# Performance work log

Measured on AMD Instinct MI355X. Metric: run time of the kernel, lower is better.

## Reference

```python
"""One inference step of a 4-layer hybrid causal decoder (YOCO-style dual path).

Layers 0..N_A_LAYERS-1 : S5 complex-diagonal state-space mixer followed by GELU + GLU.
Layers N_A_LAYERS..DEPTH-1 : dilated sliding-window attention. Three head groups use the
  (window, dilation) pairs (128,1), (512,4), (2048,16) with ALiBi. Their outputs are merged per head
  slot, weighted by softmax denominators. Every such layer reads ONE shared K/V computed from the
  RMSNorm'd residual stream after the last SSM layer, including its second FFN.
Every layer: macaron pair of half-step SwiGLU FFNs around its token mixer, pre-RMSNorm before every
sub-layer, plain residual adds; one final RMSNorm.

Inputs
  x_prompt      (BATCH, SEQ, D_MODEL)        new sequences, positions 0..SEQ-1
  x_sample      (DEC_BATCH, DEC_SEQ, D_MODEL) new tokens at positions PAST_LEN..PAST_LEN+DEC_SEQ-1
  state_ssm_re, state_ssm_im  (N_A_LAYERS, DEC_BATCH, N_SSM_GROUPS, SSM_STATE)  complex SSM state
  cache_kv_w128  (DEC_BATCH, min(128, PAST_LEN), 2, HEADS_PER_GROUP, HEAD_DIM)  last rows of [k, v]
  cache_kv_w512  (DEC_BATCH, min(512, PAST_LEN), 2, HEADS_PER_GROUP, HEAD_DIM)
  cache_kv_w2048 (DEC_BATCH, min(2048, PAST_LEN), 2, HEADS_PER_GROUP, HEAD_DIM)
  followed by the weights.
Returns the tuple
  (y_prompt       (BATCH, SEQ, D_MODEL),
   y_sample       (DEC_BATCH, DEC_SEQ, D_MODEL),
   ssm_re_prompt, ssm_im_prompt            (N_A_LAYERS, BATCH, N_SSM_GROUPS, SSM_STATE)  final states,
   kv_w128_prompt, kv_w512_prompt, kv_w2048_prompt  (BATCH, min(W, SEQ), 2, H, E)  last rows of k/v,
   ssm_re_sample, ssm_im_sample            (N_A_LAYERS, DEC_BATCH, N_SSM_GROUPS, SSM_STATE)  updated states,
   kv_w128_sample, kv_w512_sample, kv_w2048_sample  (DEC_BATCH, DEC_SEQ, 2, H, E)  new k/v rows)
"""
import math
import jax, jax.numpy as jnp
from jax import lax

D_MODEL = 1024
BATCH = 8
SEQ = 2048
DEPTH = 4
DEC_BATCH = 32
DEC_SEQ = 1
PAST_LEN = 8192

N_A_LAYERS = DEPTH // 2
N_B_LAYERS = DEPTH - N_A_LAYERS
SSM_GROUP = 16
N_SSM_GROUPS = D_MODEL // SSM_GROUP
SSM_STATE = 64
DT_MIN = 1e-3
DT_MAX = 1e-1
DIL_WINDOWS = (128, 512, 2048)
DIL_RATES = (1, 4, 16)
N_DIL = 3
HEADS_PER_GROUP = 8
HEAD_DIM = 64
ATTN_WIDTH = HEADS_PER_GROUP * HEAD_DIM
D_FF = 2816
EPS = 1e-6
NEG = -1e30


def _rmsnorm(x, g):
    xf = x.astype(jnp.float32)
    y = xf * lax.rsqrt(jnp.mean(xf * xf, axis=-1, keepdims=True) + EPS)
    return (y * g.astype(jnp.float32)).astype(x.dtype)


def _swiglu(x, w_in, w_out):
    hcat = x @ w_in
    return (jax.nn.silu(hcat[..., :D_FF]) * hcat[..., D_FF:]) @ w_out


def _alibi_slopes():
    n = N_DIL * HEADS_PER_GROUP
    s = jnp.exp2(-8.0 * jnp.arange(1, n + 1, dtype=jnp.float32) / n)
    return s.reshape(N_DIL, HEADS_PER_GROUP)


def _cmul_combine(e1, e2):
    a1r, a1i, b1r, b1i = e1
    a2r, a2i, b2r, b2i = e2
    return (a2r * a1r - a2i * a1i,
            a2r * a1i + a2i * a1r,
            a2r * b1r - a2i * b1i + b2r,
            a2r * b1i + a2i * b1r + b2i)


def _s5_mixer(u, s0_re, s0_im, log_dt, lam_re, lam_im, b_re, b_im, c_re, c_im, d_skip, glu_w, glu_b):
    f32 = jnp.float32
    bn, t_len, _ = u.shape
    ug = u.astype(f32).reshape(bn, t_len, N_SSM_GROUPS, SSM_GROUP)
    dt = jnp.exp(log_dt.astype(f32))[:, None]
    lr = lam_re.astype(f32)
    li = lam_im.astype(f32)
    mag = jnp.exp(lr * dt)
    ar = mag * jnp.cos(li * dt)
    ai = mag * jnp.sin(li * dt)
    den = lr * lr + li * li
    cr = ((ar - 1.0) * lr + ai * li) / den
    ci = (ai * lr - (ar - 1.0) * li) / den
    br = b_re.astype(f32)
    bi = b_im.astype(f32)
    bbr = cr[..., None] * br - ci[..., None] * bi
    bbi = cr[..., None] * bi + ci[..., None] * br
    bu_r = jnp.einsum('btgh,gph->tbgp', ug, bbr)
    bu_i = jnp.einsum('btgh,gph->tbgp', ug, bbi)
    if s0_re is not None:
        s0r = s0_re.astype(f32)
        s0i = s0_im.astype(f32)
        bu_r = bu_r.at[0].add(ar * s0r - ai * s0i)
        bu_i = bu_i.at[0].add(ar * s0i + ai * s0r)
    a_r = jnp.broadcast_to(ar, (t_len, 1) + ar.shape)
    a_i = jnp.broadcast_to(ai, (t_len, 1) + ai.shape)
    _, _, xr, xi = lax.associative_scan(_cmul_combine, (a_r, a_i, bu_r, bu_i), axis=0)
    y = (jnp.einsum('tbgp,ghp->btgh', xr, c_re.astype(f32))
         - jnp.einsum('tbgp,ghp->btgh', xi, c_im.astype(f32))
         + d_skip.astype(f32) * ug)
    act = jax.nn.gelu(y.reshape(bn, t_len, D_MODEL))
    z = act @ glu_w + glu_b
    out = z[..., :D_MODEL] * jax.nn.sigmoid(z[..., D_MODEL:])
    return out, xr[-1], xi[-1]


def _to_strided(t, n_res, nb, r_len, dil):
    bn, s_len = t.shape[:2]
    rest = t.shape[2:]
    pad_rest = [(0, 0)] * len(rest)
    t = jnp.pad(t, [(0, 0), (0, n_res * dil - s_len)] + pad_rest)
    t = jnp.moveaxis(t.reshape((bn, n_res, dil) + rest), 2, 1)
    t = jnp.pad(t, [(0, 0), (0, 0), (0, nb * r_len - n_res)] + pad_rest)
    return t.reshape((bn, dil, nb, r_len) + rest)


def _from_strided(t, s_len, n_res):
    bn, dil, nb, r_len = t.shape[:4]
    rest = t.shape[4:]
    t = t.reshape((bn, dil, nb * r_len) + rest)[:, :, :n_res]
    t = jnp.moveaxis(t, 1, 2)
    return t.reshape((bn, n_res * dil) + rest)[:, :s_len]


def _dilated_attn_prompt(q, k, v, dil, window, slopes):
    f32 = jnp.float32
    bn, s_len, n_h, e = q.shape
    r_len = window // dil
    n_res = -(-s_len // dil)
    nb = -(-n_res // r_len)
    qs = _to_strided(q.astype(f32), n_res, nb, r_len, dil)
    ks = _to_strided(k.astype(f32), n_res, nb, r_len, dil)
    vs = _to_strided(v.astype(f32), n_res, nb, r_len, dil)

    def with_prev(t):
        prev = jnp.pad(t, [(0, 0), (0, 0), (1, 0)] + [(0, 0)] * 3)[:, :, :-1]
        return jnp.concatenate([prev, t], axis=3)

    kb = with_prev(ks)
    vb = with_prev(vs)
    s = jnp.einsum('bdnqhe,bdnkhe->bdnqhk', qs, kb) * (e ** -0.5)
    qi = jnp.arange(r_len)[:, None]
    kj = jnp.arange(2 * r_len)[None, :]
    diff = r_len + qi - kj
    kidx = (jnp.arange(nb)[:, None, None] - 1) * r_len + kj[None]
    valid = (diff >= 0) & (diff <= r_len) & (kidx >= 0)
    bias = -slopes[None, :, None] * (dil * diff).astype(f32)[:, None, :]
    s = jnp.where(valid[:, :, None, :], s + bias, NEG)
    m = jnp.max(s, axis=-1)
    p = jnp.exp(s - m[..., None])
    l = jnp.sum(p, axis=-1)
    acc = jnp.einsum('bdnqhk,bdnkhe->bdnqhe', p, vb)
    return (_from_strided(acc, s_len, n_res), _from_strided(m, s_len, n_res),
            _from_strided(l, s_len, n_res))


def _dilated_attn_sample(q, k_new, v_new, k_buf, v_buf, dil, window, slopes):
    f32 = jnp.float32
    e = q.shape[-1]
    t_len = q.shape[1]
    lb = k_buf.shape[1]
    r_len = window // dil
    kc = jnp.concatenate([k_buf.astype(f32), k_new.astype(f32)], axis=1)
    vc = jnp.concatenate([v_buf.astype(f32), v_new.astype(f32)], axis=1)
    ti = jnp.arange(t_len)[:, None]
    kk = jnp.arange(r_len + 1)[None, :]
    idx = lb + ti - kk * dil
    valid = idx >= 0
    idxc = jnp.maximum(idx, 0)
    kg = kc[:, idxc]
    vg = vc[:, idxc]
    s = jnp.einsum('bthe,btkhe->bthk', q.astype(f32), kg) * (e ** -0.5)
    bias = -slopes[:, None] * (dil * kk).astype(f32)
    s = jnp.where(valid[:, None, :], s + bias, NEG)
    m = jnp.max(s, axis=-1)
    p = jnp.exp(s - m[..., None])
    l = jnp.sum(p, axis=-1)
    acc = jnp.einsum('bthk,btkhe->bthe', p, vg)
    return acc, m, l


def _dilated_mixer(u, kv_groups, kv_bufs, w_q, w_o):
    bn, t_len, _ = u.shape
    q = (u @ w_q).reshape(bn, t_len, N_DIL, HEADS_PER_GROUP, HEAD_DIM)
    slopes = _alibi_slopes()
    accs, ms, ls = [], [], []
    for g in range(N_DIL):
        k = kv_groups[g][:, :, 0]
        v = kv_groups[g][:, :, 1]
        if kv_bufs is None:
            acc, m, l = _dilated_attn_prompt(q[:, :, g], k, v, DIL_RATES[g], DIL_WINDOWS[g], slopes[g])
        else:
            acc, m, l = _dilated_attn_sample(q[:, :, g], k, v, kv_bufs[g][:, :, 0], kv_bufs[g][:, :, 1],
                                             DIL_RATES[g], DIL_WINDOWS[g], slopes[g])
        accs.append(acc)
        ms.append(m)
        ls.append(l)
    m_all = jnp.stack(ms)
    l_all = jnp.stack(ls)
    acc_all = jnp.stack(accs)
    w = jnp.exp(m_all - jnp.max(m_all, axis=0, keepdims=True))
    den = jnp.sum(w * l_all, axis=0)
    merged = jnp.sum(w[..., None] * acc_all, axis=0) / den[..., None]
    return merged.reshape(bn, t_len, ATTN_WIDTH) @ w_o


def _trunk(x, ssm_re0, ssm_im0, kv_bufs, weights):
    (norm_ffn1, ffn1_w_in, ffn1_w_out, norm_mix, norm_ffn2, ffn2_w_in, ffn2_w_out, norm_kv, norm_final,
     ssm_log_dt, ssm_lambda_re, ssm_lambda_im, ssm_b_re, ssm_b_im, ssm_c_re, ssm_c_im, ssm_d, glu_w, glu_b,
     attn_w_q, attn_w_kv, attn_w_o) = weights
    bn, t_len, _ = x.shape
    h = x
    ssm_re, ssm_im = [], []
    kv_groups = None
    for layer in range(DEPTH):
        if layer == N_A_LAYERS:
            kv = (_rmsnorm(h, norm_kv) @ attn_w_kv).reshape(bn, t_len, N_DIL, 2, HEADS_PER_GROUP, HEAD_DIM)
            kv_groups = [kv[:, :, g] for g in range(N_DIL)]
        h = h + (0.5 * _swiglu(_rmsnorm(h, norm_ffn1[layer]), ffn1_w_in[layer], ffn1_w_out[layer])).astype(h.dtype)
        u = _rmsnorm(h, norm_mix[layer])
        if layer < N_A_LAYERS:
            s0r = None if ssm_re0 is None else ssm_re0[layer]
            s0i = None if ssm_im0 is None else ssm_im0[layer]
            mix, sr, si = _s5_mixer(u, s0r, s0i, ssm_log_dt[layer], ssm_lambda_re[layer], ssm_lambda_im[layer],
                                    ssm_b_re[layer], ssm_b_im[layer], ssm_c_re[layer], ssm_c_im[layer],
                                    ssm_d[layer], glu_w[layer], glu_b[layer])
            ssm_re.append(sr)
            ssm_im.append(si)
        else:
            b = layer - N_A_LAYERS
            mix = _dilated_mixer(u, kv_groups, kv_bufs, attn_w_q[b], attn_w_o[b])
        h = h + mix.astype(h.dtype)
        h = h + (0.5 * _swiglu(_rmsnorm(h, norm_ffn2[layer]), ffn2_w_in[layer], ffn2_w_out[layer])).astype(h.dtype)
    return _rmsnorm(h, norm_final), jnp.stack(ssm_re), jnp.stack(ssm_im), kv_groups


def setup_inputs(seed: int = 0) -> dict:
    key = jax.random.key(seed)
    ks = jax.random.split(key, 32)
    f32 = jnp.float32
    nrm = lambda k, shape, s: jax.random.normal(k, shape, f32) * s
    out = {}
    out['x_prompt'] = nrm(ks[0], (BATCH, SEQ, D_MODEL), 1.0)
    out['x_sample'] = nrm(ks[1], (DEC_BATCH, DEC_SEQ, D_MODEL), 1.0)
    out['state_ssm_re'] = nrm(ks[2], (N_A_LAYERS, DEC_BATCH, N_SSM_GROUPS, SSM_STATE), 0.3)
    out['state_ssm_im'] = nrm(ks[3], (N_A_LAYERS, DEC_BATCH, N_SSM_GROUPS, SSM_STATE), 0.3)
    out['cache_kv_w128'] = nrm(ks[4], (DEC_BATCH, min(DIL_WINDOWS[0], PAST_LEN), 2, HEADS_PER_GROUP, HEAD_DIM), 1.0)
    out['cache_kv_w512'] = nrm(ks[5], (DEC_BATCH, min(DIL_WINDOWS[1], PAST_LEN), 2, HEADS_PER_GROUP, HEAD_DIM), 1.0)
    out['cache_kv_w2048'] = nrm(ks[6], (DEC_BATCH, min(DIL_WINDOWS[2], PAST_LEN), 2, HEADS_PER_GROUP, HEAD_DIM), 1.0)
    out['norm_ffn1'] = 1.0 + nrm(ks[7], (DEPTH, D_MODEL), 0.02)
    out['ffn1_w_in'] = nrm(ks[8], (DEPTH, D_MODEL, 2 * D_FF), D_MODEL ** -0.5)
    out['ffn1_w_out'] = nrm(ks[9], (DEPTH, D_FF, D_MODEL), D_FF ** -0.5)
    out['norm_mix'] = 1.0 + nrm(ks[10], (DEPTH, D_MODEL), 0.02)
    out['norm_ffn2'] = 1.0 + nrm(ks[11], (DEPTH, D_MODEL), 0.02)
    out['ffn2_w_in'] = nrm(ks[12], (DEPTH, D_MODEL, 2 * D_FF), D_MODEL ** -0.5)
    out['ffn2_w_out'] = nrm(ks[13], (DEPTH, D_FF, D_MODEL), D_FF ** -0.5)
    out['norm_kv'] = 1.0 + nrm(ks[14], (D_MODEL,), 0.02)
    out['norm_final'] = 1.0 + nrm(ks[15], (D_MODEL,), 0.02)
    out['ssm_log_dt'] = jax.random.uniform(ks[16], (N_A_LAYERS, N_SSM_GROUPS), f32,
                                           math.log(DT_MIN), math.log(DT_MAX))
    out['ssm_lambda_re'] = -0.5 + nrm(ks[17], (N_A_LAYERS, N_SSM_GROUPS, SSM_STATE), 0.01)
    out['ssm_lambda_im'] = (math.pi * jnp.arange(SSM_STATE, dtype=f32))[None, None, :] + nrm(
        ks[18], (N_A_LAYERS, N_SSM_GROUPS, SSM_STATE), 0.01)
    b_scale = (2.0 * SSM_GROUP) ** -0.5
    out['ssm_b_re'] = nrm(ks[19], (N_A_LAYERS, N_SSM_GROUPS, SSM_STATE, SSM_GROUP), b_scale)
    out['ssm_b_im'] = nrm(ks[20], (N_A_LAYERS, N_SSM_GROUPS, SSM_STATE, SSM_GROUP), b_scale)
    out['ssm_c_re'] = nrm(ks[21], (N_A_LAYERS, N_SSM_GROUPS, SSM_GROUP, SSM_STATE), 0.5)
    out['ssm_c_im'] = nrm(ks[22], (N_A_LAYERS, N_SSM_GROUPS, SSM_GROUP, SSM_STATE), 0.5)
    out['ssm_d'] = nrm(ks[23], (N_A_LAYERS, N_SSM_GROUPS, SSM_GROUP), 1.0)
    out['glu_w'] = nrm(ks[24], (N_A_LAYERS, D_MODEL, 2 * D_MODEL), D_MODEL ** -0.5)
    out['glu_b'] = nrm(ks[25], (N_A_LAYERS, 2 * D_MODEL), 0.01)
    out['attn_w_q'] = nrm(ks[26], (N_B_LAYERS, D_MODEL, N_DIL * ATTN_WIDTH), D_MODEL ** -0.5)
    out['attn_w_kv'] = nrm(ks[27], (D_MODEL, N_DIL * 2 * ATTN_WIDTH), D_MODEL ** -0.5)
    out['attn_w_o'] = nrm(ks[28], (N_B_LAYERS, ATTN_WIDTH, D_MODEL), ATTN_WIDTH ** -0.5)
    return out


def reference(x_prompt, x_sample, state_ssm_re, state_ssm_im, cache_kv_w128, cache_kv_w512, cache_kv_w2048,
              norm_ffn1, ffn1_w_in, ffn1_w_out, norm_mix, norm_ffn2, ffn2_w_in, ffn2_w_out, norm_kv, norm_final,
              ssm_log_dt, ssm_lambda_re, ssm_lambda_im, ssm_b_re, ssm_b_im, ssm_c_re, ssm_c_im, ssm_d,
              glu_w, glu_b, attn_w_q, attn_w_kv, attn_w_o):
    weights = (norm_ffn1, ffn1_w_in, ffn1_w_out, norm_mix, norm_ffn2, ffn2_w_in, ffn2_w_out, norm_kv, norm_final,
               ssm_log_dt, ssm_lambda_re, ssm_lambda_im, ssm_b_re, ssm_b_im, ssm_c_re, ssm_c_im, ssm_d,
               glu_w, glu_b, attn_w_q, attn_w_kv, attn_w_o)
    y_prompt, ssm_re_p, ssm_im_p, kv_p = _trunk(x_prompt, None, None, None, weights)
    y_sample, ssm_re_s, ssm_im_s, kv_s = _trunk(x_sample, state_ssm_re, state_ssm_im,
                                                 (cache_kv_w128, cache_kv_w512, cache_kv_w2048), weights)
    s_len = x_prompt.shape[1]
    kv128_p = kv_p[0][:, s_len - min(DIL_WINDOWS[0], s_len):]
    kv512_p = kv_p[1][:, s_len - min(DIL_WINDOWS[1], s_len):]
    kv2048_p = kv_p[2][:, s_len - min(DIL_WINDOWS[2], s_len):]
    return (y_prompt, y_sample, ssm_re_p, ssm_im_p, kv128_p, kv512_p, kv2048_p,
            ssm_re_s, ssm_im_s, kv_s[0], kv_s[1], kv_s[2])
```

## Files before the change

kernel.hip:

```cpp
#include <hip/hip_runtime.h>
#include <hip/hip_cooperative_groups.h>
#include <cstdio>
namespace cg = cooperative_groups;

#define LAS __attribute__((address_space(3)))
typedef short s16x4 __attribute__((ext_vector_type(4)));
typedef float f32x2 __attribute__((ext_vector_type(2)));
typedef float f32x16 __attribute__((ext_vector_type(16)));
typedef unsigned u32x2 __attribute__((ext_vector_type(2)));
typedef __bf16 bf16x2_t __attribute__((ext_vector_type(2)));

namespace pg8 {
#define PG8_LAS __attribute__((address_space(3)))
typedef unsigned short bf16_t;
typedef short bf16x8 __attribute__((ext_vector_type(8)));
typedef float f32x4 __attribute__((ext_vector_type(4)));
typedef unsigned u32x4 __attribute__((ext_vector_type(4)));
constexpr int BM = 256, BK = 64, HALF = 128, HTB = HALF * BK * 2  , STAGE_BYTES = 8 * HTB, NXCD = 8, WGM = 8;

__host__ __device__ __forceinline__ int lds_byte(int r, int c) { const int st = (r >> 4) * 2 + (c >> 5), rr = r & 15, cc = c & 31, ob = rr * 64 + cc * 2; return st * 1024 + (ob ^ (((ob >> 9) & 1) << 5)); }
__host__ __device__ __forceinline__ void stage_rc(int b, int& R, int& C) { const int st = b / 1024, sb = b % 1024, swz = sb ^ (((sb >> 9) & 1) << 5); R = (st >> 1) * 16 + swz / 64; C = (st & 1) * 32 + (swz % 64) / 2; }
__host__ __device__ __forceinline__ int perm32(int rho) { const int n = rho >> 4, i = rho & 15; return 8 * (i >> 2) + 4 * n + (i & 3); }

struct Unit { int pm, pn; };
struct Gemm { const bf16_t* A; const bf16_t* Bt; int M, N, K; };

struct StaticOrder {
    int nM, nN, nwg, G, c;
    __host__ __device__ void init(int M, int N, int G_, int c_) { nM = M / BM; nN = N / BM; nwg = nM * nN; G = G_; c = c_; }
    __host__ __device__ bool next(int i, Unit& u) const {
        const long L = (long)i * G + c; if (L >= nwg) return false;
        int wgid = (int)L; { const int q = nwg / NXCD, r = nwg % NXCD, xcd = wgid % NXCD, off = wgid / NXCD; wgid = (xcd < r ? xcd * (q + 1) : r * (q + 1) + (xcd - r) * q) + off; }
        const int nig = WGM * nN, gid = wgid / nig, fm = gid * WGM, gsz = (nM - fm) < WGM ? (nM - fm) : WGM;
        u.pm = fm + ((wgid % nig) % gsz); u.pn = (wgid % nig) / gsz; return true;
    }
    __device__ __forceinline__ void a_ready(const Unit&) const {}
    __device__ __forceinline__ void done(const Unit&) const {}
};
template <class Epi, class Sched>
__device__ __forceinline__ void gemm_phase(PG8_LAS unsigned char* lds, const Gemm g, const Sched& S, const Epi& E) {
    const int tid = threadIdx.x, wid = __builtin_amdgcn_readfirstlane(tid >> 6), lane = tid & 63, wr = wid >> 2, wc = wid & 3, fr = lane & 15, fq = lane >> 4;
    const int K = g.K, nt = K / BK;
    unsigned voffA[2], voffB[2];
#pragma unroll
    for (int i = 0; i < 2; ++i) { int R, C; stage_rc(tid * 16 + i * 8192, R, C); const int Rb = Epi::PERM ? ((R & ~31) + perm32(R & 31)) : R;
        voffA[i] = (unsigned)(R * K + C) * 2u; voffB[i] = (unsigned)(Rb * K + C) * 2u; }
    const size_t kstep = (size_t)(BK * 2);
    const size_t hstep = (size_t)HALF * K * 2;
    const size_t tstep = 2 * hstep;
    const unsigned ldsw = (unsigned)wid * 1024u;
    const int aoff = lds_byte(wr * 64 + fr, fq * 8), boff = lds_byte(wc * 32 + fr, fq * 8);
#define PG8_SA(b, h) (((b) * 2 + (h)) * HTB)
#define PG8_SB(b, h) ((4 + (b) * 2 + (h)) * HTB)
#define PG8_STAGE(bufoff, gbase, voff) do { _Pragma("unroll") for (int _i = 0; _i < 2; ++_i) \
        __builtin_amdgcn_global_load_lds((const unsigned*)((const char*)(gbase) + (voff)[_i]), (PG8_LAS unsigned*)(lds + (bufoff) + ldsw + _i * 8192), 16, 0, 0); } while (0)
#define PG8_LDA(dst, b, h) do { _Pragma("unroll") for (int m = 0; m < 4; ++m) _Pragma("unroll") for (int k = 0; k < 2; ++k) dst[m][k] = *(const PG8_LAS bf16x8*)(lds + PG8_SA(b, h) + aoff + m * 2048 + k * 1024); } while (0)
#define PG8_LDB(dst, b, h) do { _Pragma("unroll") for (int n = 0; n < 2; ++n) _Pragma("unroll") for (int k = 0; k < 2; ++k) dst[n][k] = *(const PG8_LAS bf16x8*)(lds + PG8_SB(b, h) + boff + n * 2048 + k * 1024); } while (0)
#define PG8_MMA(ai, bj, At, Bt) do { __builtin_amdgcn_s_setprio(1); _Pragma("unroll") for (int m = 0; m < 4; ++m) _Pragma("unroll") for (int n = 0; n < 2; ++n) _Pragma("unroll") for (int k = 0; k < 2; ++k) \
        acc[ai][bj][m][n] = __builtin_amdgcn_mfma_f32_16x16x32_bf16(Bt[n][k], At[m][k], acc[ai][bj][m][n], 0, 0, 0); __builtin_amdgcn_s_setprio(0); } while (0)
#define PG8_WAIT_V(n) asm volatile("s_waitcnt vmcnt(" #n ")" ::: "memory")
#define PG8_WAIT_L(n) asm volatile("s_waitcnt lgkmcnt(" #n ")" ::: "memory")
#define PG8_BAR __builtin_amdgcn_s_barrier()
#define PG8_SCHED __builtin_amdgcn_sched_barrier(0)
    Unit cur, nxt; int ui = 0;
    if (!S.next(0, cur)) return;
    f32x4 acc[2][2][4][2];
#pragma unroll
    for (int a = 0; a < 2; ++a)
#pragma unroll
        for (int b = 0; b < 2; ++b)
#pragma unroll
            for (int m = 0; m < 4; ++m)
#pragma unroll
                for (int n = 0; n < 2; ++n) acc[a][b][m][n] = (f32x4){0.f, 0.f, 0.f, 0.f};
    bf16x8 At[4][2], B0[2][2], B1[2][2];
    const char* cA = (const char*)g.A + (size_t)cur.pm * tstep; const char* cB = (const char*)g.Bt + (size_t)cur.pn * tstep;
    S.a_ready(cur);
    PG8_STAGE(PG8_SB(0, 0), cB, voffB); PG8_STAGE(PG8_SA(0, 0), cA, voffA); PG8_STAGE(PG8_SB(0, 1), cB + hstep, voffB); PG8_STAGE(PG8_SA(0, 1), cA + hstep, voffA);
    if (wr == 1) PG8_BAR;
    PG8_WAIT_V(4); PG8_BAR;
    PG8_STAGE(PG8_SB(1, 0), cB + kstep, voffB); PG8_STAGE(PG8_SA(1, 0), cA + kstep, voffA); PG8_STAGE(PG8_SB(1, 1), cB + hstep + kstep, voffB);
    PG8_WAIT_V(6); PG8_BAR;
    for (;;) {
        const bool has_next = S.next(ui + 1, nxt);
        const char* nA = has_next ? (const char*)g.A + (size_t)nxt.pm * tstep : cA; const char* nB = has_next ? (const char*)g.Bt + (size_t)nxt.pn * tstep : cB;
        for (int t = 0; t < nt; t += 2) {
            const bool last = (t == nt - 2);
            const char* a1 = cA + (size_t)(t + 1) * kstep;
            const char* a2 = last ? nA : cA + (size_t)(t + 2) * kstep; const char* b2 = last ? nB : cB + (size_t)(t + 2) * kstep;
            const char* a3 = a2 + kstep; const char* b3 = b2 + kstep;
            if (last && has_next) S.a_ready(nxt);
            PG8_LDB(B0, 0, 0); PG8_SCHED; PG8_LDA(At, 0, 0); PG8_STAGE(PG8_SA(1, 1), a1 + hstep, voffA);
            PG8_WAIT_L(8); PG8_BAR; PG8_WAIT_L(0); PG8_MMA(0, 0, At, B0); PG8_BAR; PG8_SCHED;
            PG8_LDB(B1, 0, 1); PG8_STAGE(PG8_SB(0, 0), b2, voffB);
            PG8_BAR; PG8_WAIT_L(0); PG8_MMA(0, 1, At, B1); PG8_BAR;
            PG8_LDA(At, 0, 1); PG8_STAGE(PG8_SA(0, 0), a2, voffA);
            PG8_BAR; PG8_WAIT_L(0); PG8_MMA(1, 0, At, B0); PG8_BAR; PG8_SCHED;
            PG8_STAGE(PG8_SB(0, 1), b2 + hstep, voffB);
            PG8_WAIT_V(6); PG8_BAR; PG8_MMA(1, 1, At, B1); PG8_BAR;
            PG8_LDB(B0, 1, 0); PG8_SCHED; PG8_LDA(At, 1, 0); PG8_STAGE(PG8_SA(0, 1), a2 + hstep, voffA);
            PG8_WAIT_L(8); PG8_BAR; PG8_WAIT_L(0); PG8_MMA(0, 0, At, B0); PG8_BAR; PG8_SCHED;
            PG8_LDB(B1, 1, 1); PG8_STAGE(PG8_SB(1, 0), b3, voffB);
            PG8_BAR; PG8_WAIT_L(0); PG8_MMA(0, 1, At, B1); PG8_BAR;
            PG8_LDA(At, 1, 1); PG8_STAGE(PG8_SA(1, 0), a3, voffA);
            PG8_BAR; PG8_WAIT_L(0); PG8_MMA(1, 0, At, B0); PG8_BAR; PG8_SCHED;
            PG8_STAGE(PG8_SB(1, 1), b3 + hstep, voffB);
            PG8_WAIT_V(6); PG8_BAR; PG8_MMA(1, 1, At, B1); PG8_BAR;
        }
        if constexpr (!Epi::AFTER_DRAIN) { E(acc, cur, wr, wc, fr, fq); S.done(cur); }
        if (!has_next) break;
#pragma unroll
        for (int a = 0; a < 2; ++a)
#pragma unroll
            for (int b = 0; b < 2; ++b)
#pragma unroll
                for (int m = 0; m < 4; ++m)
#pragma unroll
                    for (int n = 0; n < 2; ++n) acc[a][b][m][n] = (f32x4){0.f, 0.f, 0.f, 0.f};
        cur = nxt; cA = nA; cB = nB; ++ui;
    }
    PG8_WAIT_V(0);
    if (wr == 0) PG8_BAR;
    PG8_BAR;
    if constexpr (Epi::AFTER_DRAIN) { E.fused(acc, cur, wr, wc, fr, fq, lds, wid, lane); S.done(cur); }
#undef PG8_SA
#undef PG8_SB
#undef PG8_STAGE
#undef PG8_LDA
#undef PG8_LDB
#undef PG8_MMA
#undef PG8_WAIT_V
#undef PG8_WAIT_L
#undef PG8_BAR
#undef PG8_SCHED
}
}

using pg8::bf16_t; using pg8::bf16x8; using pg8::f32x4; using pg8::u32x4;

constexpr int D = 1024, SEQ = 2048, NBATCH = 8, MP = NBATCH * SEQ, NSMP = 32, MT = MP + NSMP, FF = 2816, NKVC = 3072, NQC = 1536, AW = 512;
constexpr int NWAVES = 8, NTHREADS = 512;
constexpr float EPS = 1e-6f;
constexpr int SSQ_STRIDE = 16640;
constexpr size_t O_Y = 0, O_YS = (size_t)MP * D, O_SRP = O_YS + (size_t)NSMP * D, O_SIP = O_SRP + 65536, O_KV128 = O_SIP + 65536,
                 O_KV512 = O_KV128 + (size_t)8 * 128 * 1024, O_KV2048 = O_KV512 + (size_t)8 * 512 * 1024, O_SRS = O_KV2048 + (size_t)8 * 2048 * 1024,
                 O_SIS = O_SRS + 262144, O_KVS128 = O_SIS + 262144, O_KVS512 = O_KVS128 + 32768, O_KVS2048 = O_KVS512 + 32768, O_END = O_KVS2048 + 32768;
constexpr size_t al256(size_t x) { return (x + 255) & ~(size_t)255; }
constexpr size_t SZ_UP = (size_t)2 * FF * D * 2, SZ_DN = (size_t)D * FF * 2, SZ_GLU = (size_t)2 * D * D * 2, SZ_Q = (size_t)NQC * D * 2, SZ_KV = (size_t)NKVC * D * 2, SZ_O = (size_t)D * AW * 2;
constexpr size_t WS_CTL = 0, CTL_BYTES = 65536;
constexpr size_t WS_SSQ = CTL_BYTES;
constexpr size_t WS_WUP = al256(WS_SSQ + (size_t)13 * SSQ_STRIDE * 8);
constexpr size_t WS_WDN = WS_WUP + 8 * SZ_UP + SZ_KV;
constexpr size_t WS_WGLU = WS_WDN + 8 * SZ_DN;
constexpr size_t WS_WQ = WS_WGLU + 2 * SZ_GLU;
constexpr size_t WS_WO = WS_WQ + 2 * SZ_Q;
constexpr size_t WS_HB = WS_WO + 2 * SZ_O;
constexpr size_t WS_ACT = al256(WS_HB + (size_t)MT * D * 2);
constexpr size_t WS_GACT = al256(WS_ACT + (size_t)MT * FF * 2);
constexpr size_t WS_KVB = al256(WS_GACT + (size_t)MT * D * 2);
constexpr size_t WS_QB = al256(WS_KVB + (size_t)MT * NKVC * 2);
constexpr size_t WS_AO = al256(WS_QB + (size_t)MT * NQC * 2);
constexpr size_t WS_PO = al256(WS_AO + (size_t)MT * AW * 2);
constexpr size_t WS_PM = al256(WS_PO + (size_t)2 * MP * AW * 2);
constexpr size_t WS_PL = al256(WS_PM + (size_t)2 * MP * 8 * 4);
constexpr size_t WS_END = al256(WS_PL + (size_t)2 * MP * 8 * 4);
constexpr int LDS_BYTES = 163840;

struct Params { const float* in[29]; float* out; unsigned char* ws; };

#define LDS_WAIT() asm volatile("s_waitcnt lgkmcnt(0)" ::: "memory")
__device__ __forceinline__ unsigned pk_bf16(float lo, float hi) { f32x2 v = {lo, hi}; return __builtin_bit_cast(unsigned, __builtin_convertvector(v, bf16x2_t)); }
__device__ __forceinline__ float bf2f(unsigned short b) { return __uint_as_float(((unsigned)b) << 16); }
__device__ __forceinline__ unsigned short f2bf(float f) { return (unsigned short)(pk_bf16(f, 0.f) & 0xffffu); }
__device__ __forceinline__ void st_bf16x4(bf16_t* p, f32x4 v) { u32x2 w; w.x = pk_bf16(v[0], v[1]); w.y = pk_bf16(v[2], v[3]); *(u32x2*)p = w; }
__device__ __forceinline__ float sigm_f(float a) { return __builtin_amdgcn_rcpf(1.0f + __expf(-a)); }
__device__ __forceinline__ float silu_f(float a) { return a * sigm_f(a); }
__device__ __forceinline__ float gelu_tanh_f(float y) { return y * sigm_f(1.5957691216f * (y + 0.044715f * y * y * y)); }
typedef unsigned long long ssq_t;
__device__ __forceinline__ ssq_t ssq_fix(float ss) { return (ssq_t)(ss * 1048576.0f + 0.5f); }
__device__ __forceinline__ float rstd_of(const ssq_t* ssq, int row) { return 1.0f / sqrtf((float)ssq[row] * (1.0f / (1048576.0f * 1024.0f)) + EPS); }
__device__ __forceinline__ float wave_sum(float v) {
#pragma unroll
    for (int o = 1; o < 64; o <<= 1) v += __shfl_xor(v, o);
    return v;
}
__device__ __forceinline__ float wave_max(float v) {
#pragma unroll
    for (int o = 1; o < 64; o <<= 1) v = fmaxf(v, __shfl_xor(v, o));
    return v;
}
__device__ __forceinline__ int crow(int i, int h) { return (i & 3) + 8 * (i >> 2) + 4 * h; }

#define XB_TMO      128
#define XB_XCNT(j)  (256  + 64 * (j))
#define XB_XSUB(j)  (1280 + 64 * (j))
#define XB_XGEN(j)  (2304 + 64 * (j))
#define XB_TOP      3328
#define XB_TOPGEN   3392
#define XCD_BAR_WORDS 3456
#define XB_SPIN_CAP (1u << 18)

__device__ __forceinline__ unsigned xb_ld(unsigned* p)              { return __hip_atomic_load(p, __ATOMIC_RELAXED, __HIP_MEMORY_SCOPE_AGENT); }
__device__ __forceinline__ unsigned xb_add(unsigned* p, unsigned v) { return __hip_atomic_fetch_add(p, v, __ATOMIC_RELAXED, __HIP_MEMORY_SCOPE_AGENT); }
__device__ __forceinline__ unsigned xb_xcc_id() { return (unsigned)__builtin_amdgcn_s_getreg((3 << 11) | 20) & 0xFu; }
#define XB_SPIN(cond, bar) do { unsigned _sp = 0; while (cond) { __builtin_amdgcn_s_sleep(1); \
    if ((++_sp & 255u) == 0u) { if (xb_ld(&(bar)[XB_TMO])) break; if (_sp > XB_SPIN_CAP) { atomicAdd(&(bar)[XB_TMO], 1u); break; } } } } while (0)

struct XcdBarrier {
    unsigned* bar; unsigned x;
    volatile LAS unsigned* st;
};

__device__ __forceinline__ XcdBarrier xcd_barrier_post(unsigned* bar, volatile LAS unsigned* st) {
    XcdBarrier b; b.bar = bar; b.x = xb_xcc_id(); b.st = st;
    if (threadIdx.x == 0) (void)xb_add(&bar[XB_XCNT(b.x)], 1u);
    return b;
}
__device__ __forceinline__ void xcd_barrier_complete(unsigned* bar, unsigned x, unsigned& nloc, unsigned& nx) {
    const unsigned G = gridDim.x * gridDim.y * gridDim.z;
    unsigned sum, cnt, mine, sp = 0u;
    for (;;) {
        sum = 0u; cnt = 0u; mine = 0u;
#pragma unroll
        for (unsigned j = 0; j < 16; ++j) { const unsigned c = xb_ld(&bar[XB_XCNT(j)]); sum += c; cnt += (c > 0u) ? 1u : 0u; mine = (j == x) ? c : mine; }
        if (sum == G) break;
        __builtin_amdgcn_s_sleep(1);
        if ((++sp & 255u) == 0u) { if (xb_ld(&bar[XB_TMO])) break; if (sp > XB_SPIN_CAP) { atomicAdd(&bar[XB_TMO], 1u); break; } }
    }
    nloc = mine > 0u ? mine : 1u; nx = cnt > 0u ? cnt : 1u;
}

__device__ __forceinline__ void xcd_barrier(const XcdBarrier& b) {
    asm volatile("s_waitcnt vmcnt(0)" ::: "memory");
    __syncthreads();
    if (threadIdx.x == 0) {
        unsigned* bar = b.bar;
        __builtin_amdgcn_s_waitcnt(0);
        unsigned nloc = b.st[0], nx = b.st[1];
        if (nloc == 0u) { xcd_barrier_complete(bar, b.x, nloc, nx); b.st[0] = nloc; b.st[1] = nx; }
        const unsigned old = xb_add(&bar[XB_XSUB(b.x)], 1u);
        const unsigned gen = old / nloc;
        if (old + 1u == (gen + 1u) * nloc) {
            __builtin_amdgcn_fence(__ATOMIC_RELEASE, "agent");
            asm volatile("s_waitcnt vmcnt(0)" ::: "memory");
            const unsigned og = xb_add(&bar[XB_TOP], 1u);
            const unsigned tg = og / nx;
            if (og + 1u == (tg + 1u) * nx) xb_add(&bar[XB_TOPGEN], 1u);
            else XB_SPIN(xb_ld(&bar[XB_TOPGEN]) == tg, bar);
            __builtin_amdgcn_fence(__ATOMIC_ACQUIRE, "agent");
            xb_add(&bar[XB_XGEN(b.x)], 1u);
            asm volatile("s_waitcnt vmcnt(0)" ::: "memory");
        } else {
            XB_SPIN(xb_ld(&bar[XB_XGEN(b.x)]) == gen, bar);
            __builtin_amdgcn_fence(__ATOMIC_ACQUIRE, "agent");
            asm volatile("s_waitcnt vmcnt(0)" ::: "memory");
        }
    }
    __syncthreads();
}

enum { EP_UP = 0, EP_RES = 1, EP_GLU = 2, EP_Q = 3 };
struct Epi {
    static constexpr bool PERM = false, AFTER_DRAIN = false;
    int mode, nkv;
    const ssq_t* ssq_in;
    ssq_t* ssq_out;
    bf16_t* obf;
    bf16_t* kvb;
    float* h;
    const float* base_p;
    const float* base_s;
    const float* bias;
    float* out;
    float scale;

    __device__ __forceinline__ void el_up(int row, int fcol, f32x4 a, f32x4 b, float rs) const {
        f32x4 v;
#pragma unroll
        for (int j = 0; j < 4; ++j) v[j] = silu_f(a[j] * rs) * (b[j] * rs);
        st_bf16x4(obf + (size_t)row * FF + fcol, v);
    }
    __device__ __forceinline__ void el_kv(int row, int c, f32x4 a, float rs) const {
        const f32x4 v = a * rs;
        st_bf16x4(kvb + (size_t)row * NKVC + c, v);
        const int g = c >> 10, rem = c & 1023;
        if (row < MP) {
            const int b = row >> 11, t = row & 2047, Wg = 128 << (2 * g), t0 = SEQ - Wg;
            if (t >= t0) { float* o = out + (g == 0 ? O_KV128 : (g == 1 ? O_KV512 : O_KV2048)) + ((size_t)(b * Wg + t - t0)) * 1024 + rem; *(f32x4*)o = v; }
        } else {
            float* o = out + (g == 0 ? O_KVS128 : (g == 1 ? O_KVS512 : O_KVS2048)) + (size_t)(row - MP) * 1024 + rem; *(f32x4*)o = v;
        }
    }
    __device__ __forceinline__ float el_res(int row, int col, f32x4 a) const {
        const float* bp = (row < MP) ? base_p + (size_t)row * D + col : base_s + (size_t)(row - MP) * D + col;
        const f32x4 v = *(const f32x4*)bp + scale * a;
        *(f32x4*)(h + (size_t)row * D + col) = v;
        st_bf16x4(obf + (size_t)row * D + col, v);
        return (v[0] * v[0] + v[1] * v[1]) + (v[2] * v[2] + v[3] * v[3]);
    }
    __device__ __forceinline__ float el_glu(int row, int col, f32x4 a, f32x4 b) const {
        const f32x4 b1 = *(const f32x4*)(bias + col), b2 = *(const f32x4*)(bias + D + col);
        const f32x4 hv = *(const f32x4*)(h + (size_t)row * D + col);
        f32x4 v;
#pragma unroll
        for (int j = 0; j < 4; ++j) v[j] = hv[j] + (a[j] + b1[j]) * sigm_f(b[j] + b2[j]);
        *(f32x4*)(h + (size_t)row * D + col) = v;
        st_bf16x4(obf + (size_t)row * D + col, v);
        return (v[0] * v[0] + v[1] * v[1]) + (v[2] * v[2] + v[3] * v[3]);
    }
    __device__ __forceinline__ void el_q(int row, int c, f32x4 a, float rs) const {
        const f32x4 v = a * (rs * 0.125f);
        st_bf16x4(obf + (size_t)row * NQC + c, v);
    }
    __device__ __forceinline__ void ssq_add(int row, float ss, int fq) const {
        ss += __shfl_xor(ss, 16); ss += __shfl_xor(ss, 32);
        if (fq == 0) atomicAdd(ssq_out + row, ssq_fix(ss));
    }
    __device__ __forceinline__ void operator()(const f32x4 (&acc)[2][2][4][2], const pg8::Unit& u, int wr, int wc, int fr, int fq) const {
        const int row0 = u.pm * 256 + wr * 64 + fr;
        if (mode == EP_UP) {
            if (u.pn >= nkv) {
                const int f0 = (u.pn - nkv) * 128 + wc * 32 + 4 * fq;
#pragma unroll
                for (int ai = 0; ai < 2; ++ai)
#pragma unroll
                    for (int m = 0; m < 4; ++m) { const int row = row0 + ai * 128 + m * 16; const float rs = rstd_of(ssq_in, row);
#pragma unroll
                        for (int n = 0; n < 2; ++n) el_up(row, f0 + n * 16, acc[ai][0][m][n], acc[ai][1][m][n], rs); }
            } else {
                const int c0 = u.pn * 256 + wc * 32 + 4 * fq;
#pragma unroll
                for (int ai = 0; ai < 2; ++ai)
#pragma unroll
                    for (int m = 0; m < 4; ++m) { const int row = row0 + ai * 128 + m * 16; const float rs = rstd_of(ssq_in, row);
#pragma unroll
                        for (int bj = 0; bj < 2; ++bj)
#pragma unroll
                            for (int n = 0; n < 2; ++n) el_kv(row, c0 + bj * 128 + n * 16, acc[ai][bj][m][n], rs); }
            }
        } else if (mode == EP_RES) {
            const int c0 = u.pn * 256 + wc * 32 + 4 * fq;
#pragma unroll
            for (int ai = 0; ai < 2; ++ai)
#pragma unroll
                for (int m = 0; m < 4; ++m) { const int row = row0 + ai * 128 + m * 16; float ss = 0.f;
#pragma unroll
                    for (int bj = 0; bj < 2; ++bj)
#pragma unroll
                        for (int n = 0; n < 2; ++n) ss += el_res(row, c0 + bj * 128 + n * 16, acc[ai][bj][m][n]);
                    ssq_add(row, ss, fq); }
        } else if (mode == EP_GLU) {
            const int c0 = u.pn * 128 + wc * 32 + 4 * fq;
#pragma unroll
            for (int ai = 0; ai < 2; ++ai)
#pragma unroll
                for (int m = 0; m < 4; ++m) { const int row = row0 + ai * 128 + m * 16; float ss = 0.f;
#pragma unroll
                    for (int n = 0; n < 2; ++n) ss += el_glu(row, c0 + n * 16, acc[ai][0][m][n], acc[ai][1][m][n]);
                    ssq_add(row, ss, fq); }
        } else {
            const int c0 = u.pn * 256 + wc * 32 + 4 * fq;
#pragma unroll
            for (int ai = 0; ai < 2; ++ai)
#pragma unroll
                for (int m = 0; m < 4; ++m) { const int row = row0 + ai * 128 + m * 16; const float rs = rstd_of(ssq_in, row);
#pragma unroll
                    for (int bj = 0; bj < 2; ++bj)
#pragma unroll
                        for (int n = 0; n < 2; ++n) el_q(row, c0 + bj * 128 + n * 16, acc[ai][bj][m][n], rs); }
        }
    }
};

__device__ __forceinline__ void small_gemm(const Epi& E, const bf16_t* A  , const bf16_t* Bt, int K, int lane, int wave) {
    const int r16 = lane & 15, q4 = lane >> 4;
    int nitems;
    if (E.mode == EP_UP) nitems = 176 + E.nkv * 16; else if (E.mode == EP_Q) nitems = 96; else nitems = 64;
    for (int it = blockIdx.x + gridDim.x * wave; it < nitems; it += gridDim.x * NWAVES) {
        int n0 = 0, n1 = 0, ocol = 0; bool kvstrip = false;
        if (E.mode == EP_UP) {
            if (it < E.nkv * 16) { kvstrip = true; n0 = 16 * it; n1 = n0; ocol = n0; }
            else { const int p = it - E.nkv * 16, pnu = p >> 3, s = p & 7; n0 = E.nkv * 256 + pnu * 256 + 16 * s; n1 = n0 + 128; ocol = pnu * 128 + 16 * s; }
        } else if (E.mode == EP_GLU) { const int pn = it >> 3, s = it & 7; n0 = pn * 256 + 16 * s; n1 = n0 + 128; ocol = pn * 128 + 16 * s; }
        else { n0 = 16 * it; n1 = n0; ocol = n0; }
        const bf16_t* a0p = A + (size_t)r16 * K + 8 * q4; const bf16_t* a1p = a0p + (size_t)16 * K;
        const bf16_t* b0p = Bt + (size_t)(n0 + r16) * K + 8 * q4; const bf16_t* b1p = Bt + (size_t)(n1 + r16) * K + 8 * q4;
        f32x4 acc00 = {0.f, 0.f, 0.f, 0.f}, acc01 = acc00, acc10 = acc00, acc11 = acc00;
#pragma unroll 4
        for (int kk = 0; kk < K; kk += 32) {
            const bf16x8 a0 = *(const bf16x8*)(a0p + kk), a1 = *(const bf16x8*)(a1p + kk), b0 = *(const bf16x8*)(b0p + kk), b1 = *(const bf16x8*)(b1p + kk);
            acc00 = __builtin_amdgcn_mfma_f32_16x16x32_bf16(b0, a0, acc00, 0, 0, 0);
            acc01 = __builtin_amdgcn_mfma_f32_16x16x32_bf16(b0, a1, acc01, 0, 0, 0);
            acc10 = __builtin_amdgcn_mfma_f32_16x16x32_bf16(b1, a0, acc10, 0, 0, 0);
            acc11 = __builtin_amdgcn_mfma_f32_16x16x32_bf16(b1, a1, acc11, 0, 0, 0);
        }
        const int col = ocol + 4 * q4;
#pragma unroll
        for (int rt = 0; rt < 2; ++rt) {
            const int row = MP + 16 * rt + r16; const f32x4 va = rt ? acc01 : acc00, vb = rt ? acc11 : acc10;
            if (E.mode == EP_UP) { const float rs = rstd_of(E.ssq_in, row); if (kvstrip) E.el_kv(row, col, va, rs); else E.el_up(row, col, va, vb, rs); }
            else if (E.mode == EP_RES) { const float ss = E.el_res(row, col, va); E.ssq_add(row, ss, q4); }
            else if (E.mode == EP_GLU) { const float ss = E.el_glu(row, col, va, vb); E.ssq_add(row, ss, q4); }
            else { const float rs = rstd_of(E.ssq_in, row); E.el_q(row, col, va, rs); }
        }
    }
}

struct MatDesc { const float* W; const float* g; bf16_t* WT; int K, N, half; };
__device__ __forceinline__ bf16_t* wup_ptr(unsigned char* ws, int i) { return (bf16_t*)(ws + WS_WUP + (size_t)i * SZ_UP + (i >= 4 ? SZ_KV : 0)); }
__device__ __forceinline__ bf16_t* wkv_ptr(unsigned char* ws) { return (bf16_t*)(ws + WS_WUP + 4 * SZ_UP); }
__device__ __forceinline__ MatDesc mat_desc(const Params& P, int mi) {
    MatDesc d;
    if (mi < 8) { const int l = mi >> 1, f = mi & 1; d.W = P.in[f ? 12 : 8] + (size_t)l * D * 2 * FF; d.g = P.in[f ? 11 : 7] + l * D; d.WT = wup_ptr(P.ws, mi); d.K = D; d.N = 2 * FF; d.half = FF; }
    else if (mi < 16) { const int i = mi - 8, l = i >> 1, f = i & 1; d.W = P.in[f ? 13 : 9] + (size_t)l * FF * D; d.g = nullptr; d.WT = (bf16_t*)(P.ws + WS_WDN + (size_t)i * SZ_DN); d.K = FF; d.N = D; d.half = 0; }
    else if (mi < 18) { const int l = mi - 16; d.W = P.in[24] + (size_t)l * D * 2 * D; d.g = nullptr; d.WT = (bf16_t*)(P.ws + WS_WGLU + (size_t)l * SZ_GLU); d.K = D; d.N = 2 * D; d.half = D; }
    else if (mi < 20) { const int b = mi - 18; d.W = P.in[26] + (size_t)b * D * NQC; d.g = P.in[10] + (2 + b) * D; d.WT = (bf16_t*)(P.ws + WS_WQ + (size_t)b * SZ_Q); d.K = D; d.N = NQC; d.half = 0; }
    else if (mi == 20) { d.W = P.in[27]; d.g = P.in[14]; d.WT = wkv_ptr(P.ws); d.K = D; d.N = NKVC; d.half = 0; }
    else { const int b = mi - 21; d.W = P.in[28] + (size_t)b * AW * D; d.g = nullptr; d.WT = (bf16_t*)(P.ws + WS_WO + (size_t)b * SZ_O); d.K = AW; d.N = D; d.half = 0; }
    return d;
}
__device__ __forceinline__ void conv_item(const MatDesc& d, LAS float* scr, int item, int lane) {
    const int nblk = d.N / 32, kb = item / nblk, nb = item % nblk, k0 = 64 * kb, n0 = 32 * nb;
    int n0p = n0;
    if (d.half) { const int second = n0 >= d.half, m = second ? n0 - d.half : n0; n0p = 256 * (m >> 7) + (second ? 128 : 0) + (m & 127); }
#pragma unroll 8
    for (int i = 0; i < 32; ++i) { const int kk = 2 * i + (lane >> 5); float v = d.W[(size_t)(k0 + kk) * d.N + n0 + (lane & 31)]; if (d.g) v *= d.g[k0 + kk]; scr[kk * 33 + (lane & 31)] = v; }
    LDS_WAIT();
    const int c = lane & 7;
#pragma unroll
    for (int j = 0; j < 4; ++j) { const int n = (lane >> 3) + 8 * j; const LAS float* s = scr + (8 * c) * 33 + n;
        u32x4 o; o.x = pk_bf16(s[0 * 33], s[1 * 33]); o.y = pk_bf16(s[2 * 33], s[3 * 33]); o.z = pk_bf16(s[4 * 33], s[5 * 33]); o.w = pk_bf16(s[6 * 33], s[7 * 33]);
        *(u32x4*)(d.WT + (size_t)(n0p + n) * d.K + k0 + 8 * c) = o; }
    LDS_WAIT();
}
__device__ __forceinline__ void prologue(const Params& P, LAS unsigned char* lds, int lane, int wave) {
    LAS float* scr = (LAS float*)(lds + wave * 16384);
    const int gw = blockIdx.x * NWAVES + wave, NGW = gridDim.x * NWAVES;
    int rot = 0;
    for (int mi = 0; mi < 23; ++mi) {
        const MatDesc d = mat_desc(P, mi);
        const int nitems = (d.K / 64) * (d.N / 32);
        int first = gw - rot; if (first < 0) first += NGW;
        for (int it = first; it < nitems; it += NGW) conv_item(d, scr, it, lane);
        rot = (rot + nitems) % NGW;
    }
    bf16_t* HB = (bf16_t*)(P.ws + WS_HB); ssq_t* SSQ = (ssq_t*)(P.ws + WS_SSQ);
    for (int row = gw; row < MT; row += NGW) {
        const float* src = row < MP ? P.in[0] + (size_t)row * D : P.in[1] + (size_t)(row - MP) * D;
        float ss = 0.f;
#pragma unroll
        for (int j = 0; j < 4; ++j) { const f32x4 v = *(const f32x4*)(src + 4 * lane + 256 * j); ss += (v[0] * v[0] + v[1] * v[1]) + (v[2] * v[2] + v[3] * v[3]); st_bf16x4(HB + (size_t)row * D + 4 * lane + 256 * j, v); }
        ss = wave_sum(ss);
        if (lane == 0) SSQ[row] = ssq_fix(ss);
    }
    for (int i = blockIdx.x * NTHREADS + threadIdx.x; i < 12 * SSQ_STRIDE; i += gridDim.x * NTHREADS) SSQ[SSQ_STRIDE + i] = 0ull;
}
__device__ __forceinline__ void final_norm(const Params& P, int lane, int wave) {
    const int gw = blockIdx.x * NWAVES + wave, NGW = gridDim.x * NWAVES;
    const ssq_t* SSQ = (const ssq_t*)(P.ws + WS_SSQ) + 12 * SSQ_STRIDE; const float* g = P.in[15];
    for (int row = gw; row < MT; row += NGW) {
        const float rs = rstd_of(SSQ, row); float* hp = P.out + (size_t)row * D;
#pragma unroll
        for (int j = 0; j < 4; ++j) { const f32x4 v = *(const f32x4*)(hp + 4 * lane + 256 * j), gv = *(const f32x4*)(g + 4 * lane + 256 * j); *(f32x4*)(hp + 4 * lane + 256 * j) = v * rs * gv; }
    }
}

#define MFMA32(a, b, c) __builtin_amdgcn_mfma_f32_32x32x16_bf16((a), (b), (c), 0, 0, 0)
__device__ __forceinline__ bf16x8 pack8(float a0, float a1, float a2, float a3, float a4, float a5, float a6, float a7) {
    u32x4 w; w.x = pk_bf16(a0, a1); w.y = pk_bf16(a2, a3); w.z = pk_bf16(a4, a5); w.w = pk_bf16(a6, a7); return __builtin_bit_cast(bf16x8, w);
}
struct Disc { float ar, ai, cr, ci, a16r, a16i; };
__device__ __forceinline__ Disc ssm_disc(const Params& P, int lg, int p) {
    Disc d; const float dt = expf(P.in[16][lg]), lr = P.in[17][lg * 64 + p], li = P.in[18][lg * 64 + p];
    const float mag = expf(lr * dt), ang = li * dt; d.ar = mag * cosf(ang); d.ai = mag * sinf(ang);
    const float den = lr * lr + li * li; d.cr = ((d.ar - 1.0f) * lr + d.ai * li) / den; d.ci = (d.ai * lr - (d.ar - 1.0f) * li) / den;
    const float mag16 = expf(lr * dt * 16.0f), ang16 = ang * 16.0f; d.a16r = mag16 * cosf(ang16); d.a16i = mag16 * sinf(ang16);
    return d;
}
__device__ __forceinline__ void ssm_sample_item(const Params& P, int layer, int item, int lane, const ssq_t* SSQ) {
    const int b = item >> 6, g = item & 63, row = MP + b, p = lane, lg = layer * 64 + g;
    const float rs = rstd_of(SSQ, row);
    const Disc dc = ssm_disc(P, lg, p);
    const float* hrow = P.out + (size_t)row * D + g * 16; const float* gm = P.in[10] + layer * D + g * 16;
    const float* brp = P.in[19] + ((size_t)lg * 64 + p) * 16; const float* bip = P.in[20] + ((size_t)lg * 64 + p) * 16;
    float bur = 0.f, bui = 0.f;
#pragma unroll
    for (int ch = 0; ch < 16; ++ch) { const float u = hrow[ch] * rs * gm[ch], br = brp[ch], bi = bip[ch]; bur += u * (dc.cr * br - dc.ci * bi); bui += u * (dc.cr * bi + dc.ci * br); }
    const size_t si = (((size_t)layer * NSMP + b) * 64 + g) * 64 + p;
    const float s0r = P.in[2][si], s0i = P.in[3][si];
    const float xr = dc.ar * s0r - dc.ai * s0i + bur, xi = dc.ar * s0i + dc.ai * s0r + bui;
    P.out[O_SRS + si] = xr; P.out[O_SIS + si] = xi;
    float myy = 0.f;
#pragma unroll
    for (int hh = 0; hh < 16; ++hh) { const float part = xr * P.in[21][((size_t)lg * 16 + hh) * 64 + p] - xi * P.in[22][((size_t)lg * 16 + hh) * 64 + p]; const float tot = wave_sum(part); if (lane == hh) myy = tot; }
    if (lane < 16) { const float u = hrow[lane] * rs * gm[lane]; const float y = myy + P.in[23][lg * 16 + lane] * u;
        ((bf16_t*)(P.ws + WS_GACT))[(size_t)row * D + g * 16 + lane] = f2bf(gelu_tanh_f(y)); }
}
__device__ __forceinline__ void ssm_prompt(const Params& P, int layer, LAS unsigned char* lds, const ssq_t* SSQ, int tid, int lane, int wave) {
    LAS float* Sre = (LAS float*)lds;
    LAS float* Sim = (LAS float*)(lds + 66560);
    LAS float* LA = (LAS float*)(lds + 133120);
    LAS float* LA16 = (LAS float*)(lds + 134144);
    LAS float* LC = (LAS float*)(lds + 135168);
    const bf16_t* HB = (const bf16_t*)(P.ws + WS_HB); bf16_t* GACT = (bf16_t*)(P.ws + WS_GACT);
    const int r = lane & 31, half = lane >> 5, it2 = wave >> 2, w4 = wave & 3, c = 32 * w4 + r;
    f32x16 zero16;
#pragma unroll
    for (int i = 0; i < 16; ++i) zero16[i] = 0.f;
    for (int pair = blockIdx.x; pair < 256; pair += gridDim.x) {
        const int item = 2 * pair + it2, b = item >> 6, g = item & 63, lg = layer * 64 + g;
        __syncthreads();
        if (tid < 128) { const int j2 = tid >> 6, p = tid & 63, itm = 2 * pair + j2; const Disc dc = ssm_disc(P, layer * 64 + (itm & 63), p); const int o = (j2 * 64 + p) * 2;
            LA[o] = dc.ar; LA[o + 1] = dc.ai; LA16[o] = dc.a16r; LA16[o + 1] = dc.a16i; LC[o] = dc.cr; LC[o + 1] = dc.ci; }
        __syncthreads();
        bf16x8 bfr[2], bfi[2];
#pragma unroll
        for (int pt = 0; pt < 2; ++pt) { const int p = 32 * pt + r; const float cr = LC[(it2 * 64 + p) * 2], ci = LC[(it2 * 64 + p) * 2 + 1];
            const float* brp = P.in[19] + ((size_t)lg * 64 + p) * 16 + 4 * half; const float* bip = P.in[20] + ((size_t)lg * 64 + p) * 16 + 4 * half; const float* gm = P.in[10] + layer * D + g * 16 + 4 * half;
            float vr[8], vi[8];
#pragma unroll
            for (int j = 0; j < 8; ++j) { const int o = (j & 3) + 8 * (j >> 2); const float br = brp[o], bi = bip[o], gmv = gm[o]; vr[j] = (cr * br - ci * bi) * gmv; vi[j] = (cr * bi + ci * br) * gmv; }
            bfr[pt] = pack8(vr[0], vr[1], vr[2], vr[3], vr[4], vr[5], vr[6], vr[7]); bfi[pt] = pack8(vi[0], vi[1], vi[2], vi[3], vi[4], vi[5], vi[6], vi[7]); }
        LAS bf16x8* LCF = (LAS bf16x8*)(lds + 136192) + it2 * 512;
        if (w4 == 0) {
#pragma unroll
            for (int tau = 0; tau < 4; ++tau)
#pragma unroll
                for (int s = 0; s < 2; ++s) { const float* cp = (tau < 2 ? P.in[21] : P.in[22]) + ((size_t)lg * 16 + (r & 15)) * 64 + 32 * (tau & 1) + 16 * s + 4 * half; const float sg = (r < 16) ? (tau < 2 ? 1.0f : -1.0f) : 0.0f;
                    LCF[(tau * 2 + s) * 64 + lane] = pack8(cp[0] * sg, cp[1] * sg, cp[2] * sg, cp[3] * sg, cp[8] * sg, cp[9] * sg, cp[10] * sg, cp[11] * sg); }
        }
        float dsk[8];
#pragma unroll
        for (int i = 0; i < 8; ++i) { const int hh = (i & 3) + 8 * (i >> 2) + 4 * half; dsk[i] = P.in[23][lg * 16 + hh] * P.in[10][layer * D + g * 16 + hh]; }
        const size_t row0 = (size_t)b * SEQ + 16 * c;
        const LAS float* la = LA + (it2 * 64 + 4 * half) * 2;
        float xr[2][16], xi[2][16];
#pragma unroll
        for (int pt = 0; pt < 2; ++pt)
#pragma unroll
            for (int i = 0; i < 16; ++i) { xr[pt][i] = 0.f; xi[pt][i] = 0.f; }
#define SSM_STEP_UPDATE(ub, rs) do { _Pragma("unroll") for (int pt = 0; pt < 2; ++pt) { const f32x16 bur = MFMA32(bfr[pt], ub, zero16), bui = MFMA32(bfi[pt], ub, zero16); \
            _Pragma("unroll") for (int q = 0; q < 4; ++q) { const f32x4 a01 = *(const LAS f32x4*)(la + (32 * pt + 8 * q) * 2), a23 = *(const LAS f32x4*)(la + (32 * pt + 8 * q) * 2 + 4); \
                const float av[8] = {a01[0], a01[1], a01[2], a01[3], a23[0], a23[1], a23[2], a23[3]}; \
                _Pragma("unroll") for (int e = 0; e < 4; ++e) { const int i = 4 * q + e; const float ar = av[2 * e], ai = av[2 * e + 1]; \
                    const float nr = ar * xr[pt][i] - ai * xi[pt][i] + (rs) * bur[i], ni = ar * xi[pt][i] + ai * xr[pt][i] + (rs) * bui[i]; xr[pt][i] = nr; xi[pt][i] = ni; } \
                __builtin_amdgcn_sched_barrier(0); } } } while (0)
        for (int t0 = 0; t0 < 16; ++t0) {
            const size_t row = row0 + t0; const bf16_t* up = HB + row * D + g * 16 + 4 * half;
            const s16x4 u0 = *(const s16x4*)up, u1 = *(const s16x4*)(up + 8); const bf16x8 ub = __builtin_shufflevector(u0, u1, 0, 1, 2, 3, 4, 5, 6, 7);
            const float rs = rstd_of(SSQ, (int)row);
            SSM_STEP_UPDATE(ub, rs);
        }
#pragma unroll
        for (int pt = 0; pt < 2; ++pt)
#pragma unroll
            for (int i = 0; i < 16; ++i) { const int p = 32 * pt + crow(i, half), o = (it2 * 128 + c) * 65 + p; Sre[o] = xr[pt][i]; Sim[o] = xi[pt][i]; }
        __syncthreads();
        if (tid < 128) { const int j2 = tid >> 6, p = tid & 63; const float a16r = LA16[(j2 * 64 + p) * 2], a16i = LA16[(j2 * 64 + p) * 2 + 1]; float rr = 0.f, ri = 0.f;
            for (int cc = 0; cc < 128; ++cc) { const int o = (j2 * 128 + cc) * 65 + p; const float sr = Sre[o], si = Sim[o]; Sre[o] = rr; Sim[o] = ri;
                const float nr = a16r * rr - a16i * ri + sr, ni = a16r * ri + a16i * rr + si; rr = nr; ri = ni; }
            const int itm = 2 * pair + j2; const size_t so = (((size_t)layer * NBATCH + (itm >> 6)) * 64 + (itm & 63)) * 64 + p;
            P.out[O_SRP + so] = rr; P.out[O_SIP + so] = ri; }
        __syncthreads();
#pragma unroll
        for (int pt = 0; pt < 2; ++pt)
#pragma unroll
            for (int i = 0; i < 16; ++i) { const int p = 32 * pt + crow(i, half), o = (it2 * 128 + c) * 65 + p; xr[pt][i] = Sre[o]; xi[pt][i] = Sim[o]; }
        for (int t0 = 0; t0 < 16; ++t0) {
            const size_t row = row0 + t0; const bf16_t* up = HB + row * D + g * 16 + 4 * half;
            const s16x4 u0 = *(const s16x4*)up, u1 = *(const s16x4*)(up + 8); const bf16x8 ub = __builtin_shufflevector(u0, u1, 0, 1, 2, 3, 4, 5, 6, 7);
            const float rs = rstd_of(SSQ, (int)row);
            SSM_STEP_UPDATE(ub, rs);
            f32x16 yT = zero16;
#pragma unroll
            for (int pt = 0; pt < 2; ++pt)
#pragma unroll
                for (int s = 0; s < 2; ++s) {
                    const bf16x8 xsr = pack8(xr[pt][8 * s], xr[pt][8 * s + 1], xr[pt][8 * s + 2], xr[pt][8 * s + 3], xr[pt][8 * s + 4], xr[pt][8 * s + 5], xr[pt][8 * s + 6], xr[pt][8 * s + 7]);
                    const bf16x8 xsi = pack8(xi[pt][8 * s], xi[pt][8 * s + 1], xi[pt][8 * s + 2], xi[pt][8 * s + 3], xi[pt][8 * s + 4], xi[pt][8 * s + 5], xi[pt][8 * s + 6], xi[pt][8 * s + 7]);
                    yT = MFMA32(LCF[(pt * 2 + s) * 64 + lane], xsr, yT); yT = MFMA32(LCF[((2 + pt) * 2 + s) * 64 + lane], xsi, yT); __builtin_amdgcn_sched_barrier(0); }
            f32x4 y0, y1;
#pragma unroll
            for (int i = 0; i < 4; ++i) { y0[i] = gelu_tanh_f(yT[i] + dsk[i] * (bf2f((unsigned short)ub[i]) * rs)); y1[i] = gelu_tanh_f(yT[4 + i] + dsk[4 + i] * (bf2f((unsigned short)ub[4 + i]) * rs)); }
            bf16_t* op = GACT + row * D + g * 16 + 4 * half; st_bf16x4(op, y0); st_bf16x4(op + 8, y1);
        }
#undef SSM_STEP_UPDATE
    }
}

__device__ __forceinline__ void attn_tile(const Params& P, int b, int hs, int g, int rho, int i0, int lane, bool last) {
    const bf16_t* QB = (const bf16_t*)(P.ws + WS_QB); const bf16_t* KVB = (const bf16_t*)(P.ws + WS_KVB);
    bf16_t* PO = (bf16_t*)(P.ws + WS_PO); float* PM = (float*)(P.ws + WS_PM); float* PL = (float*)(P.ws + WS_PL); bf16_t* AO = (bf16_t*)(P.ws + WS_AO);
    const int r = lane & 31, half = lane >> 5, d = 1 << (2 * g);
    const int iq = i0 + r; const size_t rowq = (size_t)b * SEQ + rho + d * iq;
    const float slope_d = exp2f(-(float)(g * 8 + hs + 1) * (1.0f / 3.0f)) * (float)d;
    f32x16 zero16;
#pragma unroll
    for (int i = 0; i < 16; ++i) zero16[i] = 0.f;
    bf16x8 qf[4];
#pragma unroll
    for (int s = 0; s < 4; ++s) qf[s] = *(const bf16x8*)(QB + rowq * NQC + g * 512 + hs * 64 + 16 * s + 8 * half);
    const int lim = iq < 128 ? iq : 128;
    float m = -1e20f, l = 0.f;
    f32x16 o0 = zero16, o1 = zero16;
    const bf16_t* vbase = KVB + ((size_t)b * SEQ + rho) * NKVC + g * 1024 + 512 + hs * 64 + r;
#pragma unroll 1
    for (int kt = 0; kt < 5; ++kt) {
        int ik = i0 - 128 + 32 * kt + r; ik = ik < 0 ? 0 : ik;
        const bf16_t* kp = KVB + ((size_t)b * SEQ + rho + d * ik) * NKVC + g * 1024 + hs * 64 + 8 * half;
        f32x16 st = zero16;
#pragma unroll
        for (int s = 0; s < 4; ++s) st = MFMA32(*(const bf16x8*)(kp + 16 * s), qf[s], st);
        float tm = -1e30f;
        const int dbase = r + 128 - 32 * kt - 4 * half;
#pragma unroll
        for (int i = 0; i < 16; ++i) { const int diff = dbase - ((i & 3) + 8 * (i >> 2)); const bool valid = diff >= 0 && diff <= lim;
            const float sv = valid ? st[i] - slope_d * (float)diff : -1e30f; st[i] = sv; tm = fmaxf(tm, sv); }
        tm = fmaxf(tm, __shfl_xor(tm, 32));
        const float mn = fmaxf(m, tm), alpha = __expf(m - mn); m = mn;
        float ls = 0.f;
#pragma unroll
        for (int i = 0; i < 16; ++i) { const float p = __expf(st[i] - mn); st[i] = p; ls += p; }
        ls += __shfl_xor(ls, 32);
        l = l * alpha + ls;
#pragma unroll
        for (int i = 0; i < 16; ++i) { o0[i] *= alpha; o1[i] *= alpha; }
#pragma unroll
        for (int s2 = 0; s2 < 2; ++s2) {
            const bf16x8 pf = pack8(st[8 * s2], st[8 * s2 + 1], st[8 * s2 + 2], st[8 * s2 + 3], st[8 * s2 + 4], st[8 * s2 + 5], st[8 * s2 + 6], st[8 * s2 + 7]);
            bf16x8 v0, v1;
#pragma unroll
            for (int j = 0; j < 8; ++j) { int key = i0 - 128 + 32 * kt + 16 * s2 + 8 * (j >> 2) + 4 * half + (j & 3); key = key < 0 ? 0 : key;
                const bf16_t* vp = vbase + (size_t)(d * key) * NKVC; v0[j] = (short)vp[0]; v1[j] = (short)vp[32]; }
            o0 = MFMA32(v0, pf, o0); o1 = MFMA32(v1, pf, o1);
        }
    }
    if (!last) {
        const float inv = 1.0f / l; const size_t pr = (size_t)(g - 1) * MP + rowq;
#pragma unroll
        for (int q = 0; q < 4; ++q) { const int e0 = 8 * q + 4 * half;
            st_bf16x4(PO + pr * AW + hs * 64 + e0, (f32x4){o0[4 * q] * inv, o0[4 * q + 1] * inv, o0[4 * q + 2] * inv, o0[4 * q + 3] * inv});
            st_bf16x4(PO + pr * AW + hs * 64 + 32 + e0, (f32x4){o1[4 * q] * inv, o1[4 * q + 1] * inv, o1[4 * q + 2] * inv, o1[4 * q + 3] * inv}); }
        if (half == 0) { PM[pr * 8 + hs] = m; PL[pr * 8 + hs] = l; }
    } else {
        const size_t p1 = rowq, p2 = (size_t)MP + rowq;
        const float m1 = PM[p1 * 8 + hs], l1 = PL[p1 * 8 + hs], m2 = PM[p2 * 8 + hs], l2 = PL[p2 * 8 + hs];
        const float mm = fmaxf(m, fmaxf(m1, m2)); const float w0 = __expf(m - mm), w1 = __expf(m1 - mm) * l1, w2 = __expf(m2 - mm) * l2;
        const float inv = 1.0f / (w0 * l + w1 + w2);
#pragma unroll
        for (int q = 0; q < 4; ++q)
#pragma unroll
            for (int et = 0; et < 2; ++et) { const int e0 = 32 * et + 8 * q + 4 * half;
                const u32x2 a = *(const u32x2*)(PO + p1 * AW + hs * 64 + e0), c = *(const u32x2*)(PO + p2 * AW + hs * 64 + e0);
                const float a0 = __uint_as_float(a.x << 16), a1 = __uint_as_float(a.x & 0xffff0000u), a2 = __uint_as_float(a.y << 16), a3 = __uint_as_float(a.y & 0xffff0000u);
                const float c0 = __uint_as_float(c.x << 16), c1 = __uint_as_float(c.x & 0xffff0000u), c2 = __uint_as_float(c.y << 16), c3 = __uint_as_float(c.y & 0xffff0000u);
                f32x4 v;
                v[0] = (w0 * (et ? o1[4 * q] : o0[4 * q]) + w1 * a0 + w2 * c0) * inv; v[1] = (w0 * (et ? o1[4 * q + 1] : o0[4 * q + 1]) + w1 * a1 + w2 * c1) * inv;
                v[2] = (w0 * (et ? o1[4 * q + 2] : o0[4 * q + 2]) + w1 * a2 + w2 * c2) * inv; v[3] = (w0 * (et ? o1[4 * q + 3] : o0[4 * q + 3]) + w1 * a3 + w2 * c3) * inv;
                st_bf16x4(AO + rowq * AW + hs * 64 + e0, v); }
    }
}
__device__ __forceinline__ void attn_sample_item(const Params& P, int item, int lane, LAS float* sl) {
    const bf16_t* QB = (const bf16_t*)(P.ws + WS_QB); const bf16_t* KVB = (const bf16_t*)(P.ws + WS_KVB); bf16_t* AO = (bf16_t*)(P.ws + WS_AO);
    const int b = item >> 3, hs = item & 7; const size_t row = (size_t)MP + b;
#pragma unroll
    for (int g = 0; g < 3; ++g) sl[g * 64 + lane] = bf2f(QB[row * NQC + g * 512 + hs * 64 + lane]);
    LDS_WAIT();
    float m = -1e30f;
#pragma unroll 1
    for (int g = 0; g < 3; ++g) {
        const int d = 1 << (2 * g), Lb = 128 * d; const float slope_d = exp2f(-(float)(g * 8 + hs + 1) * (1.0f / 3.0f)) * (float)d; const float* cache = P.in[4 + g];
#pragma unroll 1
        for (int ch = 0; ch < 3; ++ch) { const int kk = ch * 64 + lane; float s = -1e30f;
            if (kk <= 128) { float dot = 0.f;
                if (kk == 0) { const bf16_t* kp = KVB + row * NKVC + g * 1024 + hs * 64;
#pragma unroll 1
                    for (int e = 0; e < 64; ++e) dot += sl[g * 64 + e] * bf2f(kp[e]); }
                else { const float* kp = cache + (((size_t)b * Lb + (size_t)(128 - kk) * d) * 2 + 0) * 512 + hs * 64;
#pragma unroll 4
                    for (int e = 0; e < 64; e += 4) { const f32x4 kv = *(const f32x4*)(kp + e); const f32x4 qv = *(const LAS f32x4*)(sl + g * 64 + e); dot += (kv[0] * qv[0] + kv[1] * qv[1]) + (kv[2] * qv[2] + kv[3] * qv[3]); } }
                s = dot - slope_d * (float)kk; }
            sl[192 + g * 192 + ch * 64 + lane] = s; m = fmaxf(m, s); }
    }
    m = wave_max(m);
    float l = 0.f;
#pragma unroll 1
    for (int idx = 0; idx < 9; ++idx) { const int j = 192 + idx * 64 + lane; const float p = __expf(sl[j] - m); l += p; sl[j] = p; }
    l = wave_sum(l);
    LDS_WAIT();
    float acc = 0.f;
#pragma unroll 1
    for (int g = 0; g < 3; ++g) {
        const int d = 1 << (2 * g), Lb = 128 * d; const float* cache = P.in[4 + g];
        acc += sl[192 + g * 192] * bf2f(KVB[row * NKVC + g * 1024 + 512 + hs * 64 + lane]);
#pragma unroll 4
        for (int kk = 1; kk <= 128; ++kk) acc += sl[192 + g * 192 + kk] * cache[(((size_t)b * Lb + (size_t)(128 - kk) * d) * 2 + 1) * 512 + hs * 64 + lane];
    }
    AO[row * AW + hs * 64 + lane] = f2bf(acc / l);
    LDS_WAIT();
}

__global__ void __launch_bounds__(NTHREADS, 2) yoco_fwd(Params P) {
    extern __shared__ __attribute__((aligned(16))) unsigned char shm[];
    LAS unsigned char* lds = (LAS unsigned char*)shm;
    const int tid = threadIdx.x, lane = tid & 63, wave = __builtin_amdgcn_readfirstlane(tid >> 6);
    cg::grid_group grid = cg::this_grid();
    volatile LAS unsigned* MISC = (volatile LAS unsigned*)(lds + LDS_BYTES - 64);
    if (tid < 16) MISC[tid] = 0u;
    __syncthreads();
    XcdBarrier bar = xcd_barrier_post((unsigned*)(P.ws + WS_CTL), MISC + 8);
#ifndef NO_PRO
    prologue(P, lds, lane, wave);
#endif
    grid.sync();
    ssq_t* SSQ = (ssq_t*)(P.ws + WS_SSQ);
    bf16_t* HB = (bf16_t*)(P.ws + WS_HB); bf16_t* ACT = (bf16_t*)(P.ws + WS_ACT); bf16_t* GACT = (bf16_t*)(P.ws + WS_GACT);
    bf16_t* KVB = (bf16_t*)(P.ws + WS_KVB); bf16_t* QB = (bf16_t*)(P.ws + WS_QB); bf16_t* AO = (bf16_t*)(P.ws + WS_AO);
    const int gw = blockIdx.x * NWAVES + wave, NGW = gridDim.x * NWAVES;
    for (int step = 0; step < 28; ++step) {
        int l, k;
        int lane_s = threadIdx.x & 63, tid_s = threadIdx.x;
        asm volatile("" : "+v"(lane_s), "+v"(tid_s));
        int f = 0;
        if (step < 12) { l = step / 6; const int s = step % 6; k = (s == 0 || s == 4) ? 0 : (s == 1 || s == 5) ? 1 : (s == 2 ? 2 : 3); f = s >= 4; }
        else { const int s2 = step - 12; l = 2 + s2 / 8; const int s = s2 % 8; k = (s == 0 || s == 6) ? 0 : (s == 1 || s == 7) ? 1 : (s + 2); f = s >= 6; }
        if (k == 0 || k == 1 || k == 3 || k == 4 || k == 7) {
            Epi E; E.mode = EP_UP; E.nkv = 0; E.ssq_in = SSQ; E.ssq_out = SSQ; E.obf = HB; E.kvb = KVB; E.h = P.out; E.base_p = P.out; E.base_s = P.out + (size_t)MP * D; E.bias = P.in[25]; E.out = P.out; E.scale = 1.0f;
            pg8::Gemm g; g.M = MP; const bf16_t* As;
            if (k == 0) { const int i = 2 * l + f; E.mode = EP_UP; E.nkv = (l == 2 && f == 0) ? 12 : 0; E.ssq_in = SSQ + (size_t)(f ? 3 * l + 2 : 3 * l) * SSQ_STRIDE; E.obf = ACT;
                g.A = HB; g.Bt = E.nkv ? wkv_ptr(P.ws) : wup_ptr(P.ws, i); g.N = 2 * FF + E.nkv * 256; g.K = D; As = HB + (size_t)MP * D; }
            else if (k == 1) { const int i = 2 * l + f; E.mode = EP_RES; E.scale = 0.5f; if (l == 0 && f == 0) { E.base_p = P.in[0]; E.base_s = P.in[1]; }
                E.ssq_out = SSQ + (size_t)(f ? 3 * l + 3 : 3 * l + 1) * SSQ_STRIDE; E.obf = HB;
                g.A = ACT; g.Bt = (const bf16_t*)(P.ws + WS_WDN + (size_t)i * SZ_DN); g.N = D; g.K = FF; As = ACT + (size_t)MP * FF; }
            else if (k == 3) { E.mode = EP_GLU; E.bias = P.in[25] + l * 2 * D; E.ssq_out = SSQ + (size_t)(3 * l + 2) * SSQ_STRIDE; E.obf = HB;
                g.A = GACT; g.Bt = (const bf16_t*)(P.ws + WS_WGLU + (size_t)l * SZ_GLU); g.N = 2 * D; g.K = D; As = GACT + (size_t)MP * D; }
            else if (k == 4) { E.mode = EP_Q; E.ssq_in = SSQ + (size_t)(3 * l + 1) * SSQ_STRIDE; E.obf = QB;
                g.A = HB; g.Bt = (const bf16_t*)(P.ws + WS_WQ + (size_t)(l - 2) * SZ_Q); g.N = NQC; g.K = D; As = HB + (size_t)MP * D; }
            else { E.mode = EP_RES; E.scale = 1.0f; E.ssq_out = SSQ + (size_t)(3 * l + 2) * SSQ_STRIDE; E.obf = HB;
                g.A = AO; g.Bt = (const bf16_t*)(P.ws + WS_WO + (size_t)(l - 2) * SZ_O); g.N = D; g.K = AW; As = AO + (size_t)MP * AW; }
#ifndef NO_SG
            small_gemm(E, As, g.Bt, g.K, lane_s, wave);
#endif
            pg8::StaticOrder S; S.init(g.M, g.N, (int)gridDim.x, (int)blockIdx.x);
#ifndef NO_GEMM
            pg8::gemm_phase<Epi, pg8::StaticOrder>(lds, g, S, E);
#endif
        } else if (k == 2) {
            const ssq_t* ssq = SSQ + (size_t)(3 * l + 1) * SSQ_STRIDE;
#ifndef NO_SSMS
            for (int it = blockIdx.x + gridDim.x * wave; it < NSMP * 64; it += NGW) ssm_sample_item(P, l, it, lane_s, ssq);
#endif
#ifndef NO_SSMP
            ssm_prompt(P, l, lds, ssq, tid_s, lane_s, wave);
#endif
        } else if (k == 5) {
#ifndef NO_ATTS
            for (int it = blockIdx.x + gridDim.x * wave; it < NSMP * 8; it += NGW) attn_sample_item(P, it, lane_s, (LAS float*)(lds + wave * 4096));
#endif
            for (int id = gw; id < 64 * 128; id += NGW) { const int bh = id >> 7, r = id & 127, g = 1 + (r >> 6), r2 = r & 63; const int rho = (g == 1) ? (r2 >> 4) : (r2 >> 2), itile = (g == 1) ? (r2 & 15) : (r2 & 3);
#ifndef NO_ATT
                attn_tile(P, bh >> 3, bh & 7, g, rho, 32 * itile, lane_s, false);
#endif
 }
        } else {
            for (int id = gw; id < 64 * 64; id += NGW) { const int bh = id >> 6, itile = id & 63;
#ifndef NO_ATT
 attn_tile(P, bh >> 3, bh & 7, 0, 0, 32 * itile, lane_s, true);
#endif
 }
        }
        xcd_barrier(bar);
    }
    final_norm(P, lane, wave);
}

extern "C" void kernel_launch(void* const* d_in, const int* in_sizes, int n_in, void* d_out, int out_size, void* d_ws, size_t ws_size, hipStream_t stream) {
    static int grid = 0;
    if (grid == 0) {
        if (n_in != 29 || (size_t)out_size != O_END || ws_size < WS_END) { fprintf(stderr, "kernel_launch: unexpected shapes (n_in %d, out %d, ws %zu; need 29, %zu, >= %zu)\n", n_in, out_size, ws_size, (size_t)O_END, (size_t)WS_END); grid = -1; return; }
        int dev = 0, cus = 0, per_cu = 0;
        if (hipGetDevice(&dev) != hipSuccess || hipDeviceGetAttribute(&cus, hipDeviceAttributeMultiprocessorCount, dev) != hipSuccess) { grid = -1; return; }
        if (hipFuncSetAttribute((const void*)yoco_fwd, hipFuncAttributeMaxDynamicSharedMemorySize, LDS_BYTES) != hipSuccess) { fprintf(stderr, "kernel_launch: hipFuncSetAttribute failed\n"); grid = -1; return; }
        if (hipOccupancyMaxActiveBlocksPerMultiprocessor(&per_cu, (const void*)yoco_fwd, NTHREADS, LDS_BYTES) != hipSuccess || per_cu < 1) { fprintf(stderr, "kernel_launch: occupancy query says %d\n", per_cu); per_cu = 1; }
        (void)hipGetLastError();
        grid = cus;
    }
    if (grid < 0) return;
    (void)hipMemsetAsync((char*)d_ws + WS_CTL, 0, CTL_BYTES, stream);
    Params p{};
    for (int i = 0; i < 29; ++i) p.in[i] = (const float*)d_in[i];
    p.out = (float*)d_out; p.ws = (unsigned char*)d_ws;
    void* args[] = {&p};
    hipError_t e = hipLaunchCooperativeKernel((const void*)yoco_fwd, dim3(grid), dim3(NTHREADS), args, LDS_BYTES, stream);
    if (e != hipSuccess) fprintf(stderr, "kernel_launch: cooperative launch failed: %s (grid %d)\n", hipGetErrorString(e), grid);
}
```

Before: 4.805 ms.

## Restructure epilogues, split-K small GEMM, prefetching, and dynamic attention tile scheduling

Many unrelated changes land together. Epilogues now hoist rstd and preload the residual and bias before their loops. The small decode GEMM is split along K across the 8 waves with an LDS reduction and now runs after the big GEMM. Weight conversion uses wider 64-column tiles with vector loads, and SSM prompt B fragments are moved into LDS with next-row input prefetching. Attention K/V loads are software-prefetched, the sample attention uses vectorized cache reads, and attention tiles are handed out dynamically per block through an LDS atomic counter. Each piece targets memory latency or load imbalance, at the cost of extra LDS traffic, more syncs, and higher register pressure.

After: 4.069 ms. -15.3%, faster.

```diff
diff --git a/kernel.hip b/kernel.hip
--- a/kernel.hip
+++ b/kernel.hip
@@ -2,6 +2,7 @@
 #include <hip/hip_cooperative_groups.h>
 #include <cstdio>
 namespace cg = cooperative_groups;
+
 
 #define LAS __attribute__((address_space(3)))
 typedef short s16x4 __attribute__((ext_vector_type(4)));
@@ -318,91 +319,128 @@
     }
     __device__ __forceinline__ void operator()(const f32x4 (&acc)[2][2][4][2], const pg8::Unit& u, int wr, int wc, int fr, int fq) const {
         const int row0 = u.pm * 256 + wr * 64 + fr;
-        if (mode == EP_UP) {
-            if (u.pn >= nkv) {
+        if (mode == EP_UP || mode == EP_Q) {
+            float rs[2][4];
+#pragma unroll
+            for (int ai = 0; ai < 2; ++ai)
+#pragma unroll
+                for (int m = 0; m < 4; ++m) rs[ai][m] = rstd_of(ssq_in, row0 + ai * 128 + m * 16);
+            if (mode == EP_Q) {
+                const int c0 = u.pn * 256 + wc * 32 + 4 * fq;
+#pragma unroll
+                for (int ai = 0; ai < 2; ++ai)
+#pragma unroll
+                    for (int m = 0; m < 4; ++m) { const int row = row0 + ai * 128 + m * 16;
+#pragma unroll
+                        for (int bj = 0; bj < 2; ++bj)
+#pragma unroll
+                            for (int n = 0; n < 2; ++n) el_q(row, c0 + bj * 128 + n * 16, acc[ai][bj][m][n], rs[ai][m]); }
+            } else if (u.pn >= nkv) {
                 const int f0 = (u.pn - nkv) * 128 + wc * 32 + 4 * fq;
+#ifndef REP_EPI
+#define REP_EPI 1
+#endif
+                for (int rep = 0; rep < REP_EPI; ++rep)
 #pragma unroll
                 for (int ai = 0; ai < 2; ++ai)
 #pragma unroll
-                    for (int m = 0; m < 4; ++m) { const int row = row0 + ai * 128 + m * 16; const float rs = rstd_of(ssq_in, row);
-#pragma unroll
-                        for (int n = 0; n < 2; ++n) el_up(row, f0 + n * 16, acc[ai][0][m][n], acc[ai][1][m][n], rs); }
+                    for (int m = 0; m < 4; ++m) { const int row = row0 + ai * 128 + m * 16;
+#pragma unroll
+                        for (int n = 0; n < 2; ++n) el_up(row, f0 + n * 16, acc[ai][0][m][n], acc[ai][1][m][n], rs[ai][m]); }
             } else {
                 const int c0 = u.pn * 256 + wc * 32 + 4 * fq;
 #pragma unroll
                 for (int ai = 0; ai < 2; ++ai)
 #pragma unroll
-                    for (int m = 0; m < 4; ++m) { const int row = row0 + ai * 128 + m * 16; const float rs = rstd_of(ssq_in, row);
+                    for (int m = 0; m < 4; ++m) { const int row = row0 + ai * 128 + m * 16;
 #pragma unroll
                         for (int bj = 0; bj < 2; ++bj)
 #pragma unroll
-                            for (int n = 0; n < 2; ++n) el_kv(row, c0 + bj * 128 + n * 16, acc[ai][bj][m][n], rs); }
+                            for (int n = 0; n < 2; ++n) el_kv(row, c0 + bj * 128 + n * 16, acc[ai][bj][m][n], rs[ai][m]); }
             }
         } else if (mode == EP_RES) {
             const int c0 = u.pn * 256 + wc * 32 + 4 * fq;
 #pragma unroll
             for (int ai = 0; ai < 2; ++ai)
 #pragma unroll
+              for (int mh = 0; mh < 2; ++mh) {
+                f32x4 bv[2][2][2];
+#pragma unroll
+                for (int m = 0; m < 2; ++m)
+#pragma unroll
+                    for (int bj = 0; bj < 2; ++bj)
+#pragma unroll
+                        for (int n = 0; n < 2; ++n) bv[m][bj][n] = *(const f32x4*)(base_p + (size_t)(row0 + ai * 128 + (2 * mh + m) * 16) * D + c0 + bj * 128 + n * 16);
+#pragma unroll
+                for (int m = 0; m < 2; ++m) { const int row = row0 + ai * 128 + (2 * mh + m) * 16; float ss = 0.f;
+#pragma unroll
+                    for (int bj = 0; bj < 2; ++bj)
+#pragma unroll
+                        for (int n = 0; n < 2; ++n) { const int col = c0 + bj * 128 + n * 16; const f32x4 v = bv[m][bj][n] + scale * acc[ai][bj][2 * mh + m][n];
+                            *(f32x4*)(h + (size_t)row * D + col) = v; st_bf16x4(obf + (size_t)row * D + col, v); ss += (v[0] * v[0] + v[1] * v[1]) + (v[2] * v[2] + v[3] * v[3]); }
+                    ssq_add(row, ss, fq); }
+              }
+        } else {
+            const int c0 = u.pn * 128 + wc * 32 + 4 * fq;
+            f32x4 b1[2], b2[2];
+#pragma unroll
+            for (int n = 0; n < 2; ++n) { b1[n] = *(const f32x4*)(bias + c0 + n * 16); b2[n] = *(const f32x4*)(bias + D + c0 + n * 16); }
+#pragma unroll
+            for (int ai = 0; ai < 2; ++ai) {
+                f32x4 hv[4][2];
+#pragma unroll
+                for (int m = 0; m < 4; ++m)
+#pragma unroll
+                    for (int n = 0; n < 2; ++n) hv[m][n] = *(const f32x4*)(h + (size_t)(row0 + ai * 128 + m * 16) * D + c0 + n * 16);
+#pragma unroll
                 for (int m = 0; m < 4; ++m) { const int row = row0 + ai * 128 + m * 16; float ss = 0.f;
 #pragma unroll
-                    for (int bj = 0; bj < 2; ++bj)
-#pragma unroll
-                        for (int n = 0; n < 2; ++n) ss += el_res(row, c0 + bj * 128 + n * 16, acc[ai][bj][m][n]);
+                    for (int n = 0; n < 2; ++n) { const int col = c0 + n * 16; f32x4 v;
+#pragma unroll
+                        for (int j = 0; j < 4; ++j) v[j] = hv[m][n][j] + (acc[ai][0][m][n][j] + b1[n][j]) * sigm_f(acc[ai][1][m][n][j] + b2[n][j]);
+                        *(f32x4*)(h + (size_t)row * D + col) = v; st_bf16x4(obf + (size_t)row * D + col, v); ss += (v[0] * v[0] + v[1] * v[1]) + (v[2] * v[2] + v[3] * v[3]); }
                     ssq_add(row, ss, fq); }
-        } else if (mode == EP_GLU) {
-            const int c0 = u.pn * 128 + wc * 32 + 4 * fq;
-#pragma unroll
-            for (int ai = 0; ai < 2; ++ai)
-#pragma unroll
-                for (int m = 0; m < 4; ++m) { const int row = row0 + ai * 128 + m * 16; float ss = 0.f;
-#pragma unroll
-                    for (int n = 0; n < 2; ++n) ss += el_glu(row, c0 + n * 16, acc[ai][0][m][n], acc[ai][1][m][n]);
-                    ssq_add(row, ss, fq); }
-        } else {
-            const int c0 = u.pn * 256 + wc * 32 + 4 * fq;
-#pragma unroll
-            for (int ai = 0; ai < 2; ++ai)
-#pragma unroll
-                for (int m = 0; m < 4; ++m) { const int row = row0 + ai * 128 + m * 16; const float rs = rstd_of(ssq_in, row);
-#pragma unroll
-                    for (int bj = 0; bj < 2; ++bj)
-#pragma unroll
-                        for (int n = 0; n < 2; ++n) el_q(row, c0 + bj * 128 + n * 16, acc[ai][bj][m][n], rs); }
+            }
         }
     }
 };
 
-__device__ __forceinline__ void small_gemm(const Epi& E, const bf16_t* A  , const bf16_t* Bt, int K, int lane, int wave) {
+__device__ __forceinline__ void small_gemm(const Epi& E, const bf16_t* A  , const bf16_t* Bt, int K, int lane, int wave, LAS unsigned char* lds) {
     const int r16 = lane & 15, q4 = lane >> 4;
+    LAS f32x4* red = (LAS f32x4*)lds;
     int nitems;
     if (E.mode == EP_UP) nitems = 176 + E.nkv * 16; else if (E.mode == EP_Q) nitems = 96; else nitems = 64;
-    for (int it = blockIdx.x + gridDim.x * wave; it < nitems; it += gridDim.x * NWAVES) {
+    const int kper = K >> 3, kbeg = wave * kper;
+    for (int it = (int)(gridDim.x - 1 - blockIdx.x); it < nitems; it += gridDim.x) {
         int n0 = 0, n1 = 0, ocol = 0; bool kvstrip = false;
         if (E.mode == EP_UP) {
             if (it < E.nkv * 16) { kvstrip = true; n0 = 16 * it; n1 = n0; ocol = n0; }
             else { const int p = it - E.nkv * 16, pnu = p >> 3, s = p & 7; n0 = E.nkv * 256 + pnu * 256 + 16 * s; n1 = n0 + 128; ocol = pnu * 128 + 16 * s; }
         } else if (E.mode == EP_GLU) { const int pn = it >> 3, s = it & 7; n0 = pn * 256 + 16 * s; n1 = n0 + 128; ocol = pn * 128 + 16 * s; }
         else { n0 = 16 * it; n1 = n0; ocol = n0; }
-        const bf16_t* a0p = A + (size_t)r16 * K + 8 * q4; const bf16_t* a1p = a0p + (size_t)16 * K;
-        const bf16_t* b0p = Bt + (size_t)(n0 + r16) * K + 8 * q4; const bf16_t* b1p = Bt + (size_t)(n1 + r16) * K + 8 * q4;
+        const bf16_t* a0p = A + (size_t)r16 * K + 8 * q4 + kbeg; const bf16_t* a1p = a0p + (size_t)16 * K;
+        const bf16_t* b0p = Bt + (size_t)(n0 + r16) * K + 8 * q4 + kbeg; const bf16_t* b1p = Bt + (size_t)(n1 + r16) * K + 8 * q4 + kbeg;
         f32x4 acc00 = {0.f, 0.f, 0.f, 0.f}, acc01 = acc00, acc10 = acc00, acc11 = acc00;
-#pragma unroll 4
-        for (int kk = 0; kk < K; kk += 32) {
+        for (int kk = 0; kk < kper; kk += 32) {
             const bf16x8 a0 = *(const bf16x8*)(a0p + kk), a1 = *(const bf16x8*)(a1p + kk), b0 = *(const bf16x8*)(b0p + kk), b1 = *(const bf16x8*)(b1p + kk);
             acc00 = __builtin_amdgcn_mfma_f32_16x16x32_bf16(b0, a0, acc00, 0, 0, 0);
             acc01 = __builtin_amdgcn_mfma_f32_16x16x32_bf16(b0, a1, acc01, 0, 0, 0);
             acc10 = __builtin_amdgcn_mfma_f32_16x16x32_bf16(b1, a0, acc10, 0, 0, 0);
             acc11 = __builtin_amdgcn_mfma_f32_16x16x32_bf16(b1, a1, acc11, 0, 0, 0);
         }
-        const int col = ocol + 4 * q4;
-#pragma unroll
-        for (int rt = 0; rt < 2; ++rt) {
-            const int row = MP + 16 * rt + r16; const f32x4 va = rt ? acc01 : acc00, vb = rt ? acc11 : acc10;
+        red[(wave * 4 + 0) * 64 + lane] = acc00; red[(wave * 4 + 1) * 64 + lane] = acc01; red[(wave * 4 + 2) * 64 + lane] = acc10; red[(wave * 4 + 3) * 64 + lane] = acc11;
+        __syncthreads();
+        if (wave < 2) {
+            const int rt = wave; f32x4 va = {0.f, 0.f, 0.f, 0.f}, vb = va;
+#pragma unroll
+            for (int w2 = 0; w2 < 8; ++w2) { va += red[(w2 * 4 + rt) * 64 + lane]; vb += red[(w2 * 4 + 2 + rt) * 64 + lane]; }
+            const int col = ocol + 4 * q4, row = MP + 16 * rt + r16;
             if (E.mode == EP_UP) { const float rs = rstd_of(E.ssq_in, row); if (kvstrip) E.el_kv(row, col, va, rs); else E.el_up(row, col, va, vb, rs); }
             else if (E.mode == EP_RES) { const float ss = E.el_res(row, col, va); E.ssq_add(row, ss, q4); }
             else if (E.mode == EP_GLU) { const float ss = E.el_glu(row, col, va, vb); E.ssq_add(row, ss, q4); }
             else { const float rs = rstd_of(E.ssq_in, row); E.el_q(row, col, va, rs); }
         }
+        __syncthreads();
     }
 }
 
@@ -420,26 +458,34 @@
     return d;
 }
 __device__ __forceinline__ void conv_item(const MatDesc& d, LAS float* scr, int item, int lane) {
-    const int nblk = d.N / 32, kb = item / nblk, nb = item % nblk, k0 = 64 * kb, n0 = 32 * nb;
+    const int nblk = d.N / 64, kb = item / nblk, nb = item % nblk, k0 = 64 * kb, n0 = 64 * nb;
     int n0p = n0;
     if (d.half) { const int second = n0 >= d.half, m = second ? n0 - d.half : n0; n0p = 256 * (m >> 7) + (second ? 128 : 0) + (m & 127); }
-#pragma unroll 8
-    for (int i = 0; i < 32; ++i) { const int kk = 2 * i + (lane >> 5); float v = d.W[(size_t)(k0 + kk) * d.N + n0 + (lane & 31)]; if (d.g) v *= d.g[k0 + kk]; scr[kk * 33 + (lane & 31)] = v; }
+    const int lr = lane >> 4, lc = (lane & 15) * 4;
+    f32x4 v[16];
+#pragma unroll
+    for (int i = 0; i < 16; ++i) v[i] = *(const f32x4*)(d.W + (size_t)(k0 + 4 * i + lr) * d.N + n0 + lc);
+    if (d.g) {
+#pragma unroll
+        for (int i = 0; i < 16; ++i) v[i] = v[i] * d.g[k0 + 4 * i + lr];
+    }
+#pragma unroll
+    for (int i = 0; i < 16; ++i) { LAS float* w = scr + (4 * i + lr) * 65 + lc; w[0] = v[i][0]; w[1] = v[i][1]; w[2] = v[i][2]; w[3] = v[i][3]; }
     LDS_WAIT();
     const int c = lane & 7;
 #pragma unroll
-    for (int j = 0; j < 4; ++j) { const int n = (lane >> 3) + 8 * j; const LAS float* s = scr + (8 * c) * 33 + n;
-        u32x4 o; o.x = pk_bf16(s[0 * 33], s[1 * 33]); o.y = pk_bf16(s[2 * 33], s[3 * 33]); o.z = pk_bf16(s[4 * 33], s[5 * 33]); o.w = pk_bf16(s[6 * 33], s[7 * 33]);
+    for (int j = 0; j < 8; ++j) { const int n = (lane >> 3) + 8 * j; const LAS float* s = scr + (8 * c) * 65 + n;
+        u32x4 o; o.x = pk_bf16(s[0 * 65], s[1 * 65]); o.y = pk_bf16(s[2 * 65], s[3 * 65]); o.z = pk_bf16(s[4 * 65], s[5 * 65]); o.w = pk_bf16(s[6 * 65], s[7 * 65]);
         *(u32x4*)(d.WT + (size_t)(n0p + n) * d.K + k0 + 8 * c) = o; }
     LDS_WAIT();
 }
 __device__ __forceinline__ void prologue(const Params& P, LAS unsigned char* lds, int lane, int wave) {
-    LAS float* scr = (LAS float*)(lds + wave * 16384);
+    LAS float* scr = (LAS float*)(lds + wave * 16640);
     const int gw = blockIdx.x * NWAVES + wave, NGW = gridDim.x * NWAVES;
     int rot = 0;
     for (int mi = 0; mi < 23; ++mi) {
         const MatDesc d = mat_desc(P, mi);
-        const int nitems = (d.K / 64) * (d.N / 32);
+        const int nitems = (d.K / 64) * (d.N / 64);
         int first = gw - rot; if (first < 0) first += NGW;
         for (int it = first; it < nitems; it += NGW) conv_item(d, scr, it, lane);
         rot = (rot + nitems) % NGW;
@@ -513,14 +559,16 @@
         if (tid < 128) { const int j2 = tid >> 6, p = tid & 63, itm = 2 * pair + j2; const Disc dc = ssm_disc(P, layer * 64 + (itm & 63), p); const int o = (j2 * 64 + p) * 2;
             LA[o] = dc.ar; LA[o + 1] = dc.ai; LA16[o] = dc.a16r; LA16[o + 1] = dc.a16i; LC[o] = dc.cr; LC[o + 1] = dc.ci; }
         __syncthreads();
-        bf16x8 bfr[2], bfi[2];
-#pragma unroll
-        for (int pt = 0; pt < 2; ++pt) { const int p = 32 * pt + r; const float cr = LC[(it2 * 64 + p) * 2], ci = LC[(it2 * 64 + p) * 2 + 1];
-            const float* brp = P.in[19] + ((size_t)lg * 64 + p) * 16 + 4 * half; const float* bip = P.in[20] + ((size_t)lg * 64 + p) * 16 + 4 * half; const float* gm = P.in[10] + layer * D + g * 16 + 4 * half;
-            float vr[8], vi[8];
-#pragma unroll
-            for (int j = 0; j < 8; ++j) { const int o = (j & 3) + 8 * (j >> 2); const float br = brp[o], bi = bip[o], gmv = gm[o]; vr[j] = (cr * br - ci * bi) * gmv; vi[j] = (cr * bi + ci * br) * gmv; }
-            bfr[pt] = pack8(vr[0], vr[1], vr[2], vr[3], vr[4], vr[5], vr[6], vr[7]); bfi[pt] = pack8(vi[0], vi[1], vi[2], vi[3], vi[4], vi[5], vi[6], vi[7]); }
+        LAS bf16x8* LBF = (LAS bf16x8*)(lds + 152576) + it2 * 256;
+        if (w4 == 1) {
+#pragma unroll
+            for (int pt = 0; pt < 2; ++pt) { const int p = 32 * pt + r; const float cr = LC[(it2 * 64 + p) * 2], ci = LC[(it2 * 64 + p) * 2 + 1];
+                const float* brp = P.in[19] + ((size_t)lg * 64 + p) * 16 + 4 * half; const float* bip = P.in[20] + ((size_t)lg * 64 + p) * 16 + 4 * half; const float* gm = P.in[10] + layer * D + g * 16 + 4 * half;
+                float vr[8], vi[8];
+#pragma unroll
+                for (int j = 0; j < 8; ++j) { const int o = (j & 3) + 8 * (j >> 2); const float br = brp[o], bi = bip[o], gmv = gm[o]; vr[j] = (cr * br - ci * bi) * gmv; vi[j] = (cr * bi + ci * br) * gmv; }
+                LBF[pt * 64 + lane] = pack8(vr[0], vr[1], vr[2], vr[3], vr[4], vr[5], vr[6], vr[7]); LBF[(2 + pt) * 64 + lane] = pack8(vi[0], vi[1], vi[2], vi[3], vi[4], vi[5], vi[6], vi[7]); }
+        }
         LAS bf16x8* LCF = (LAS bf16x8*)(lds + 136192) + it2 * 512;
         if (w4 == 0) {
 #pragma unroll
@@ -539,16 +587,20 @@
         for (int pt = 0; pt < 2; ++pt)
 #pragma unroll
             for (int i = 0; i < 16; ++i) { xr[pt][i] = 0.f; xi[pt][i] = 0.f; }
-#define SSM_STEP_UPDATE(ub, rs) do { _Pragma("unroll") for (int pt = 0; pt < 2; ++pt) { const f32x16 bur = MFMA32(bfr[pt], ub, zero16), bui = MFMA32(bfi[pt], ub, zero16); \
+#define SSM_STEP_UPDATE(ub, rs) do { _Pragma("unroll") for (int pt = 0; pt < 2; ++pt) { const f32x16 bur = MFMA32(LBF[pt * 64 + lane], ub, zero16), bui = MFMA32(LBF[(2 + pt) * 64 + lane], ub, zero16); \
             _Pragma("unroll") for (int q = 0; q < 4; ++q) { const f32x4 a01 = *(const LAS f32x4*)(la + (32 * pt + 8 * q) * 2), a23 = *(const LAS f32x4*)(la + (32 * pt + 8 * q) * 2 + 4); \
                 const float av[8] = {a01[0], a01[1], a01[2], a01[3], a23[0], a23[1], a23[2], a23[3]}; \
                 _Pragma("unroll") for (int e = 0; e < 4; ++e) { const int i = 4 * q + e; const float ar = av[2 * e], ai = av[2 * e + 1]; \
                     const float nr = ar * xr[pt][i] - ai * xi[pt][i] + (rs) * bur[i], ni = ar * xi[pt][i] + ai * xr[pt][i] + (rs) * bui[i]; xr[pt][i] = nr; xi[pt][i] = ni; } \
                 __builtin_amdgcn_sched_barrier(0); } } } while (0)
+        __syncthreads();
+        const bf16_t* up0 = HB + row0 * D + g * 16 + 4 * half;
+        s16x4 nu0 = *(const s16x4*)up0, nu1 = *(const s16x4*)(up0 + 8); ssq_t nss = SSQ[row0];
+#pragma unroll 1
         for (int t0 = 0; t0 < 16; ++t0) {
-            const size_t row = row0 + t0; const bf16_t* up = HB + row * D + g * 16 + 4 * half;
-            const s16x4 u0 = *(const s16x4*)up, u1 = *(const s16x4*)(up + 8); const bf16x8 ub = __builtin_shufflevector(u0, u1, 0, 1, 2, 3, 4, 5, 6, 7);
-            const float rs = rstd_of(SSQ, (int)row);
+            const bf16x8 ub = __builtin_shufflevector(nu0, nu1, 0, 1, 2, 3, 4, 5, 6, 7);
+            const float rs = 1.0f / sqrtf((float)nss * (1.0f / (1048576.0f * 1024.0f)) + EPS);
+            { const int tn = t0 < 15 ? t0 + 1 : t0; const bf16_t* up = up0 + (size_t)tn * D; nu0 = *(const s16x4*)up; nu1 = *(const s16x4*)(up + 8); nss = SSQ[row0 + tn]; }
             SSM_STEP_UPDATE(ub, rs);
         }
 #pragma unroll
@@ -566,10 +618,13 @@
         for (int pt = 0; pt < 2; ++pt)
 #pragma unroll
             for (int i = 0; i < 16; ++i) { const int p = 32 * pt + crow(i, half), o = (it2 * 128 + c) * 65 + p; xr[pt][i] = Sre[o]; xi[pt][i] = Sim[o]; }
+        nu0 = *(const s16x4*)up0; nu1 = *(const s16x4*)(up0 + 8); nss = SSQ[row0];
+#pragma unroll 1
         for (int t0 = 0; t0 < 16; ++t0) {
-            const size_t row = row0 + t0; const bf16_t* up = HB + row * D + g * 16 + 4 * half;
-            const s16x4 u0 = *(const s16x4*)up, u1 = *(const s16x4*)(up + 8); const bf16x8 ub = __builtin_shufflevector(u0, u1, 0, 1, 2, 3, 4, 5, 6, 7);
-            const float rs = rstd_of(SSQ, (int)row);
+            const size_t row = row0 + t0;
+            const bf16x8 ub = __builtin_shufflevector(nu0, nu1, 0, 1, 2, 3, 4, 5, 6, 7);
+            const float rs = 1.0f / sqrtf((float)nss * (1.0f / (1048576.0f * 1024.0f)) + EPS);
+            { const int tn = t0 < 15 ? t0 + 1 : t0; const bf16_t* up = up0 + (size_t)tn * D; nu0 = *(const s16x4*)up; nu1 = *(const s16x4*)(up + 8); nss = SSQ[row0 + tn]; }
             SSM_STEP_UPDATE(ub, rs);
             f32x16 yT = zero16;
 #pragma unroll
@@ -604,13 +659,24 @@
     float m = -1e20f, l = 0.f;
     f32x16 o0 = zero16, o1 = zero16;
     const bf16_t* vbase = KVB + ((size_t)b * SEQ + rho) * NKVC + g * 1024 + 512 + hs * 64 + r;
+    bf16x8 kf[4];
+    { int ik = i0 - 128 + r; ik = ik < 0 ? 0 : ik; const bf16_t* kp = KVB + ((size_t)b * SEQ + rho + d * ik) * NKVC + g * 1024 + hs * 64 + 8 * half;
+#pragma unroll
+      for (int s = 0; s < 4; ++s) kf[s] = *(const bf16x8*)(kp + 16 * s); }
 #pragma unroll 1
     for (int kt = 0; kt < 5; ++kt) {
-        int ik = i0 - 128 + 32 * kt + r; ik = ik < 0 ? 0 : ik;
-        const bf16_t* kp = KVB + ((size_t)b * SEQ + rho + d * ik) * NKVC + g * 1024 + hs * 64 + 8 * half;
         f32x16 st = zero16;
 #pragma unroll
-        for (int s = 0; s < 4; ++s) st = MFMA32(*(const bf16x8*)(kp + 16 * s), qf[s], st);
+        for (int s = 0; s < 4; ++s) st = MFMA32(kf[s], qf[s], st);
+        { int ik = i0 - 128 + 32 * (kt < 4 ? kt + 1 : kt) + r; ik = ik < 0 ? 0 : ik; const bf16_t* kp = KVB + ((size_t)b * SEQ + rho + d * ik) * NKVC + g * 1024 + hs * 64 + 8 * half;
+#pragma unroll
+          for (int s = 0; s < 4; ++s) kf[s] = *(const bf16x8*)(kp + 16 * s); }
+        unsigned short vr0[16], vr1[16];
+#pragma unroll
+        for (int s2 = 0; s2 < 2; ++s2)
+#pragma unroll
+            for (int j = 0; j < 8; ++j) { int key = i0 - 128 + 32 * kt + 16 * s2 + 8 * (j >> 2) + 4 * half + (j & 3); key = key < 0 ? 0 : key;
+                const bf16_t* vp = vbase + (size_t)(d * key) * NKVC; vr0[8 * s2 + j] = vp[0]; vr1[8 * s2 + j] = vp[32]; }
         float tm = -1e30f;
         const int dbase = r + 128 - 32 * kt - 4 * half;
 #pragma unroll
@@ -630,8 +696,7 @@
             const bf16x8 pf = pack8(st[8 * s2], st[8 * s2 + 1], st[8 * s2 + 2], st[8 * s2 + 3], st[8 * s2 + 4], st[8 * s2 + 5], st[8 * s2 + 6], st[8 * s2 + 7]);
             bf16x8 v0, v1;
 #pragma unroll
-            for (int j = 0; j < 8; ++j) { int key = i0 - 128 + 32 * kt + 16 * s2 + 8 * (j >> 2) + 4 * half + (j & 3); key = key < 0 ? 0 : key;
-                const bf16_t* vp = vbase + (size_t)(d * key) * NKVC; v0[j] = (short)vp[0]; v1[j] = (short)vp[32]; }
+            for (int j = 0; j < 8; ++j) { v0[j] = (short)vr0[8 * s2 + j]; v1[j] = (short)vr1[8 * s2 + j]; }
             o0 = MFMA32(v0, pf, o0); o1 = MFMA32(v1, pf, o1);
         }
     }
@@ -688,15 +753,19 @@
     for (int idx = 0; idx < 9; ++idx) { const int j = 192 + idx * 64 + lane; const float p = __expf(sl[j] - m); l += p; sl[j] = p; }
     l = wave_sum(l);
     LDS_WAIT();
-    float acc = 0.f;
+    const int e4 = lane & 15, kq = lane >> 4;
+    f32x4 acc4 = {0.f, 0.f, 0.f, 0.f};
 #pragma unroll 1
     for (int g = 0; g < 3; ++g) {
-        const int d = 1 << (2 * g), Lb = 128 * d; const float* cache = P.in[4 + g];
-        acc += sl[192 + g * 192] * bf2f(KVB[row * NKVC + g * 1024 + 512 + hs * 64 + lane]);
-#pragma unroll 4
-        for (int kk = 1; kk <= 128; ++kk) acc += sl[192 + g * 192 + kk] * cache[(((size_t)b * Lb + (size_t)(128 - kk) * d) * 2 + 1) * 512 + hs * 64 + lane];
-    }
-    AO[row * AW + hs * 64 + lane] = f2bf(acc / l);
+        const int d = 1 << (2 * g), Lb = 128 * d; const float* cache = P.in[4 + g] + (((size_t)b * Lb) * 2 + 1) * 512 + hs * 64 + 4 * e4;
+        if (kq == 0) { const bf16_t* vp = KVB + row * NKVC + g * 1024 + 512 + hs * 64 + 4 * e4; const float p0 = sl[192 + g * 192];
+            acc4[0] += p0 * bf2f(vp[0]); acc4[1] += p0 * bf2f(vp[1]); acc4[2] += p0 * bf2f(vp[2]); acc4[3] += p0 * bf2f(vp[3]); }
+#pragma unroll 8
+        for (int j = 0; j < 32; ++j) { const int kk = 1 + 4 * j + kq; const float pk = sl[192 + g * 192 + kk]; const f32x4 v = *(const f32x4*)(cache + (size_t)(128 - kk) * d * 1024); acc4 += pk * v; }
+    }
+#pragma unroll
+    for (int j = 0; j < 4; ++j) { acc4[j] += __shfl_xor(acc4[j], 16); acc4[j] += __shfl_xor(acc4[j], 32); }
+    if (kq == 0) { const float inv = 1.0f / l; st_bf16x4(AO + row * AW + hs * 64 + 4 * e4, acc4 * inv); }
     LDS_WAIT();
 }
 
@@ -709,9 +778,10 @@
     if (tid < 16) MISC[tid] = 0u;
     __syncthreads();
     XcdBarrier bar = xcd_barrier_post((unsigned*)(P.ws + WS_CTL), MISC + 8);
-#ifndef NO_PRO
-    prologue(P, lds, lane, wave);
+#ifndef REP_PRO
+#define REP_PRO 1
 #endif
+    for (int rep = 0; rep < REP_PRO; ++rep) { prologue(P, lds, lane, wave); __syncthreads(); }
     grid.sync();
     ssq_t* SSQ = (ssq_t*)(P.ws + WS_SSQ);
     bf16_t* HB = (bf16_t*)(P.ws + WS_HB); bf16_t* ACT = (bf16_t*)(P.ws + WS_ACT); bf16_t* GACT = (bf16_t*)(P.ws + WS_GACT);
@@ -738,37 +808,38 @@
                 g.A = HB; g.Bt = (const bf16_t*)(P.ws + WS_WQ + (size_t)(l - 2) * SZ_Q); g.N = NQC; g.K = D; As = HB + (size_t)MP * D; }
             else { E.mode = EP_RES; E.scale = 1.0f; E.ssq_out = SSQ + (size_t)(3 * l + 2) * SSQ_STRIDE; E.obf = HB;
                 g.A = AO; g.Bt = (const bf16_t*)(P.ws + WS_WO + (size_t)(l - 2) * SZ_O); g.N = D; g.K = AW; As = AO + (size_t)MP * AW; }
-#ifndef NO_SG
-            small_gemm(E, As, g.Bt, g.K, lane_s, wave);
+            pg8::StaticOrder S; S.init(g.M, g.N, (int)gridDim.x, (int)blockIdx.x);
+#ifndef REP_UP
+#define REP_UP 1
 #endif
-            pg8::StaticOrder S; S.init(g.M, g.N, (int)gridDim.x, (int)blockIdx.x);
-#ifndef NO_GEMM
+            for (int rep = 0; rep < ((k == 0) ? REP_UP : 1); ++rep)
             pg8::gemm_phase<Epi, pg8::StaticOrder>(lds, g, S, E);
-#endif
+            small_gemm(E, As, g.Bt, g.K, lane_s, wave, lds);
         } else if (k == 2) {
             const ssq_t* ssq = SSQ + (size_t)(3 * l + 1) * SSQ_STRIDE;
-#ifndef NO_SSMS
             for (int it = blockIdx.x + gridDim.x * wave; it < NSMP * 64; it += NGW) ssm_sample_item(P, l, it, lane_s, ssq);
+#ifndef REP_SSM
+#define REP_SSM 1
 #endif
-#ifndef NO_SSMP
+            for (int rep = 0; rep < REP_SSM; ++rep)
             ssm_prompt(P, l, lds, ssq, tid_s, lane_s, wave);
+        } else if (k == 5) {
+            for (int it = blockIdx.x + gridDim.x * wave; it < NSMP * 8; it += NGW) attn_sample_item(P, it, lane_s, (LAS float*)(lds + wave * 4096));
+#ifndef REP_ATT
+#define REP_ATT 1
 #endif
-        } else if (k == 5) {
-#ifndef NO_ATTS
-            for (int it = blockIdx.x + gridDim.x * wave; it < NSMP * 8; it += NGW) attn_sample_item(P, it, lane_s, (LAS float*)(lds + wave * 4096));
-#endif
-            for (int id = gw; id < 64 * 128; id += NGW) { const int bh = id >> 7, r = id & 127, g = 1 + (r >> 6), r2 = r & 63; const int rho = (g == 1) ? (r2 >> 4) : (r2 >> 2), itile = (g == 1) ? (r2 & 15) : (r2 & 3);
-#ifndef NO_ATT
-                attn_tile(P, bh >> 3, bh & 7, g, rho, 32 * itile, lane_s, false);
-#endif
- }
+            for (int rep = 0; rep < REP_ATT; ++rep) {
+                const int per = (64 * 128 + (int)gridDim.x - 1) / (int)gridDim.x, lo = blockIdx.x * per, hi = (lo + per < 64 * 128) ? lo + per : 64 * 128;
+                for (;;) { int id = 0; if (lane_s == 0) id = (int)__hip_atomic_fetch_add((LAS unsigned*)(lds + LDS_BYTES - 64) + rep, 1u, __ATOMIC_RELAXED, __HIP_MEMORY_SCOPE_WORKGROUP); id = __builtin_amdgcn_readfirstlane(id) + lo; if (id >= hi) break;
+                    const int bh = id >> 7, r = id & 127, g = 1 + (r >> 6), r2 = r & 63; const int rho = (g == 1) ? (r2 >> 4) : (r2 >> 2), itile = (g == 1) ? (r2 & 15) : (r2 & 3);
+                    attn_tile(P, bh >> 3, bh & 7, g, rho, 32 * itile, lane_s, false); } }
         } else {
-            for (int id = gw; id < 64 * 64; id += NGW) { const int bh = id >> 6, itile = id & 63;
-#ifndef NO_ATT
- attn_tile(P, bh >> 3, bh & 7, 0, 0, 32 * itile, lane_s, true);
-#endif
- }
-        }
+            for (int rep = 0; rep < REP_ATT; ++rep) {
+                const int per = (64 * 64 + (int)gridDim.x - 1) / (int)gridDim.x, lo = blockIdx.x * per, hi = (lo + per < 64 * 64) ? lo + per : 64 * 64;
+                for (;;) { int id = 0; if (lane_s == 0) id = (int)__hip_atomic_fetch_add((LAS unsigned*)(lds + LDS_BYTES - 64) + rep, 1u, __ATOMIC_RELAXED, __HIP_MEMORY_SCOPE_WORKGROUP); id = __builtin_amdgcn_readfirstlane(id) + lo; if (id >= hi) break;
+                    const int bh = id >> 6, itile = id & 63; attn_tile(P, bh >> 3, bh & 7, 0, 0, 32 * itile, lane_s, true); } }
+        }
+        if (k == 5 || k == 6) { __syncthreads(); if (tid_s < 4) ((LAS unsigned*)(lds + LDS_BYTES - 64))[tid_s] = 0u; }
         xcd_barrier(bar);
     }
     final_norm(P, lane, wave);
```
